# Kernel tuning notes

Measured on AMD Instinct MI355X. Metric: run time of the kernel, lower is better.

Reference implementation:

```python
"""Hybrid chunk-causal streaming-encoder block (DEPTH layers).

Per layer (sandwich RMSNorm around every sub-layer):
  x <- x + 1/2 * post(SwiGLU_1(pre(x)))                      macaron half-step FFN
  h  = pre(x)
  one combined input projection of h -> [GLA q,k,v,out-gate,forget low-rank | pool input | memory query | 3 branch gates]
  A: gated linear attention (GLA), chunkwise recurrence over 64-frame chunks; every frame of chunk c reads the
     decayed state at the end of chunk c (chunk-causal)
  B: multi-scale trailing mean pooling (windows 2/4/8/16 on 4 channel groups, cumulative-sum form) minus token,
     per-group linear map, per-channel scale
  C: 4-head cross-attention into 256 RMS-normed memory tokens
  each branch -> own projection to D_MODEL, merged by per-channel sigmoid gates from h, one output projection
  x <- x + post(merged)
  x <- x + 1/2 * post(SwiGLU_2(pre(x)))                      macaron half-step FFN
  x <- RMSNorm(x)                                             block-final norm (Conformer style)
Inputs: x (BATCH, SEQ, D_MODEL), mem (BATCH, MEM_LEN, D_MODEL), per-layer params with leading DEPTH axis.
Output: (BATCH, SEQ, D_MODEL).
"""
import jax, jax.numpy as jnp
from jax import lax
import numpy as np

D_MODEL = 1024
BATCH = 8
SEQ = 4096
DEPTH = 1

CHUNK = 64
MEM_LEN = 256
GLA_HEADS = 4
GLA_DK = D_MODEL // 2
GLA_DV = D_MODEL
GLA_HDK = GLA_DK // GLA_HEADS
GLA_HDV = GLA_DV // GLA_HEADS
GLA_GATE_RANK = 16
GLA_GATE_TEMP = 16.0
POOL_WINDOWS = (2, 4, 8, 16)
POOL_GROUPS = len(POOL_WINDOWS)
POOL_WIDTH = D_MODEL // 2
POOL_GROUP_DIM = POOL_WIDTH // POOL_GROUPS
XA_HEADS = 4
XA_HEAD_DIM = 128
XA_WIDTH = XA_HEADS * XA_HEAD_DIM
N_BRANCH = 3
D_FF = 2816
EPS = 1e-6

IN_SPLITS = (GLA_DK, GLA_DK, GLA_DV, GLA_DV, GLA_GATE_RANK, POOL_WIDTH, XA_WIDTH, N_BRANCH * D_MODEL)
IN_WIDTH = sum(IN_SPLITS)


def rms_norm(x, g):
    xf = x.astype(jnp.float32)
    y = xf * lax.rsqrt(jnp.mean(xf * xf, axis=-1, keepdims=True) + EPS)
    return (y * g.astype(jnp.float32)).astype(x.dtype)


def swiglu(h, w_in, w_out):
    a, b = jnp.split(h @ w_in, 2, axis=-1)
    return (jax.nn.silu(a) * b) @ w_out


def gla_chunked(q, k, v, log_a):
    """q, k, log_a: (B, S, H, HDK); v: (B, S, H, HDV) -> (B, S, H*HDV).
    State S_c = diag(exp(sum log_a over chunk c)) S_{c-1} + sum_s (k_s * exp(b_end - b_s))^T v_s;
    every frame of chunk c outputs q_t S_c."""
    B, S = q.shape[0], q.shape[1]
    nc = S // CHUNK

    def to_chunks(t):
        return t.reshape(B, nc, CHUNK, GLA_HEADS, t.shape[-1]).transpose(1, 0, 3, 2, 4)

    qc, kc, vc = to_chunks(q), to_chunks(k), to_chunks(v)
    b = jnp.cumsum(to_chunks(log_a.astype(jnp.float32)), axis=3)
    b_end = b[:, :, :, -1:, :]
    kt = (kc.astype(jnp.float32) * jnp.exp(b_end - b)).astype(v.dtype)
    decay = jnp.exp(b_end[:, :, :, 0, :]).astype(v.dtype)

    def step(state, inp):
        q_c, k_c, v_c, d_c = inp
        state = d_c[..., None] * state + jnp.einsum('bhck,bhcv->bhkv', k_c, v_c)
        o = jnp.einsum('bhck,bhkv->bhcv', q_c, state)
        return state, o

    s0 = jnp.zeros((B, GLA_HEADS, GLA_HDK, GLA_HDV), v.dtype)
    _, o = lax.scan(step, s0, (qc, kt, vc, decay))
    return o.transpose(1, 0, 3, 2, 4).reshape(B, S, GLA_DV)


def multiscale_pool(p, w_pool, pool_scale):
    """p: (B, S, POOL_WIDTH). Group g: trailing mean over POOL_WINDOWS[g] frames minus the frame,
    then per-group linear map and per-channel scale."""
    B, S, _ = p.shape
    pg = p.reshape(B, S, POOL_GROUPS, POOL_GROUP_DIM).astype(jnp.float32)
    c0 = jnp.concatenate([jnp.zeros((B, 1, POOL_GROUPS, POOL_GROUP_DIM), jnp.float32),
                          jnp.cumsum(pg, axis=1)], axis=1)
    pos = jnp.arange(1, S + 1, dtype=jnp.float32)
    outs = []
    for g, w in enumerate(POOL_WINDOWS):
        cg = c0[:, :, g]
        lag = jnp.concatenate([jnp.zeros((B, w - 1, POOL_GROUP_DIM), jnp.float32), cg[:, :S + 1 - w]], axis=1)
        cnt = jnp.minimum(pos, float(w))[None, :, None]
        outs.append((cg[:, 1:] - lag) / cnt - pg[:, :, g])
    mixed = jnp.stack(outs, axis=2).astype(p.dtype)
    y = jnp.einsum('bsgc,gcd->bsgd', mixed, w_pool).reshape(B, S, POOL_WIDTH)
    return y * pool_scale


def memory_cross_attention(xq, mem_n, w_mem_kv):
    """xq: (B, S, XA_WIDTH) queries; mem_n: (B, M, D_MODEL) normed memory -> (B, S, XA_WIDTH)."""
    B, S, _ = xq.shape
    M = mem_n.shape[1]
    q = xq.reshape(B, S, XA_HEADS, XA_HEAD_DIM)
    k, v = jnp.split(mem_n @ w_mem_kv, 2, axis=-1)
    k = k.reshape(B, M, XA_HEADS, XA_HEAD_DIM)
    v = v.reshape(B, M, XA_HEADS, XA_HEAD_DIM)
    s = jnp.einsum('bshd,bmhd->bhsm', q, k).astype(jnp.float32) * (XA_HEAD_DIM ** -0.5)
    pr = jax.nn.softmax(s, axis=-1).astype(v.dtype)
    return jnp.einsum('bhsm,bmhd->bshd', pr, v).reshape(B, S, XA_WIDTH)


def token_mixing(h, mem, w_in, w_fu, b_f, gla_norm_g, w_pool, pool_scale, mem_norm_g, w_mem_kv,
                 w_up_gla, w_up_pool, w_up_xattn, w_o):
    B, S, _ = h.shape
    idx = np.cumsum(IN_SPLITS)[:-1].tolist()
    q, k, v, g_out, f_low, p_in, xq, gates = jnp.split(h @ w_in, idx, axis=-1)
    q = q.reshape(B, S, GLA_HEADS, GLA_HDK) * (GLA_HDK ** -0.5)
    k = k.reshape(B, S, GLA_HEADS, GLA_HDK)
    v = v.reshape(B, S, GLA_HEADS, GLA_HDV)
    f = (f_low @ w_fu + b_f).astype(jnp.float32)
    log_a = (jax.nn.log_sigmoid(f) / GLA_GATE_TEMP).reshape(B, S, GLA_HEADS, GLA_HDK)
    o = gla_chunked(q, k, v, log_a).reshape(B, S, GLA_HEADS, GLA_HDV)
    o = rms_norm(o, gla_norm_g.reshape(GLA_HEADS, GLA_HDV)).reshape(B, S, GLA_DV)
    y_a = (o * jax.nn.silu(g_out)) @ w_up_gla
    y_b = multiscale_pool(p_in, w_pool, pool_scale) @ w_up_pool
    y_c = memory_cross_attention(xq, rms_norm(mem, mem_norm_g), w_mem_kv) @ w_up_xattn
    gt = jax.nn.sigmoid(gates.reshape(B, S, N_BRANCH, D_MODEL))
    merged = gt[:, :, 0] * y_a + gt[:, :, 1] * y_b + gt[:, :, 2] * y_c
    return merged @ w_o


def setup_inputs(seed: int = 0) -> dict:
    key = jax.random.key(seed)
    ks = jax.random.split(key, 32)
    L = DEPTH

    def dense(k, shape, fan_in):
        return jax.random.normal(k, shape, jnp.float32) * (fan_in ** -0.5)

    def gain(k, n):
        return 1.0 + 0.02 * jax.random.normal(k, (L, n), jnp.float32)

    return {
        "x": jax.random.normal(ks[0], (BATCH, SEQ, D_MODEL), jnp.float32),
        "mem": jax.random.normal(ks[1], (BATCH, MEM_LEN, D_MODEL), jnp.float32),
        "ffn1_pre_g": gain(ks[2], D_MODEL),
        "ffn1_w_in": dense(ks[3], (L, D_MODEL, 2 * D_FF), D_MODEL),
        "ffn1_w_out": dense(ks[4], (L, D_FF, D_MODEL), D_FF),
        "ffn1_post_g": gain(ks[5], D_MODEL),
        "mix_pre_g": gain(ks[6], D_MODEL),
        "w_in": dense(ks[7], (L, D_MODEL, IN_WIDTH), D_MODEL),
        "w_fu": dense(ks[8], (L, GLA_GATE_RANK, GLA_DK), GLA_GATE_RANK),
        "b_f": 0.1 * jax.random.normal(ks[9], (L, GLA_DK), jnp.float32),
        "gla_norm_g": gain(ks[10], GLA_DV),
        "w_pool": dense(ks[11], (L, POOL_GROUPS, POOL_GROUP_DIM, POOL_GROUP_DIM), POOL_GROUP_DIM),
        "pool_scale": gain(ks[12], POOL_WIDTH),
        "mem_norm_g": gain(ks[13], D_MODEL),
        "w_mem_kv": dense(ks[14], (L, D_MODEL, 2 * XA_WIDTH), D_MODEL),
        "w_up_gla": dense(ks[15], (L, GLA_DV, D_MODEL), GLA_DV),
        "w_up_pool": dense(ks[16], (L, POOL_WIDTH, D_MODEL), POOL_WIDTH),
        "w_up_xattn": dense(ks[17], (L, XA_WIDTH, D_MODEL), XA_WIDTH),
        "w_o": dense(ks[18], (L, D_MODEL, D_MODEL), D_MODEL),
        "mix_post_g": gain(ks[19], D_MODEL),
        "ffn2_pre_g": gain(ks[20], D_MODEL),
        "ffn2_w_in": dense(ks[21], (L, D_MODEL, 2 * D_FF), D_MODEL),
        "ffn2_w_out": dense(ks[22], (L, D_FF, D_MODEL), D_FF),
        "ffn2_post_g": gain(ks[23], D_MODEL),
        "final_g": gain(ks[24], D_MODEL),
    }


def reference(x, mem, ffn1_pre_g, ffn1_w_in, ffn1_w_out, ffn1_post_g, mix_pre_g, w_in, w_fu, b_f,
              gla_norm_g, w_pool, pool_scale, mem_norm_g, w_mem_kv, w_up_gla, w_up_pool, w_up_xattn,
              w_o, mix_post_g, ffn2_pre_g, ffn2_w_in, ffn2_w_out, ffn2_post_g, final_g):
    for l in range(DEPTH):
        x = x + 0.5 * rms_norm(swiglu(rms_norm(x, ffn1_pre_g[l]), ffn1_w_in[l], ffn1_w_out[l]), ffn1_post_g[l])
        h = rms_norm(x, mix_pre_g[l])
        y = token_mixing(h, mem, w_in[l], w_fu[l], b_f[l], gla_norm_g[l], w_pool[l], pool_scale[l],
                         mem_norm_g[l], w_mem_kv[l], w_up_gla[l], w_up_pool[l], w_up_xattn[l], w_o[l])
        x = x + rms_norm(y, mix_post_g[l])
        x = x + 0.5 * rms_norm(swiglu(rms_norm(x, ffn2_pre_g[l]), ffn2_w_in[l], ffn2_w_out[l]), ffn2_post_g[l])
        x = rms_norm(x, final_g[l])
    return x
```

## Files before the change

### kernel.hip

```cpp
#include <hip/hip_runtime.h>
#include <hip/hip_cooperative_groups.h>
#include <cstdio>
#include <cstdint>
#define MK_MODE 0
namespace pg8 {
#define PG8_LAS __attribute__((address_space(3)))
typedef unsigned short bf16_t;
typedef short bf16x8 __attribute__((ext_vector_type(8)));
typedef float f32x4 __attribute__((ext_vector_type(4)));
typedef unsigned u32x4 __attribute__((ext_vector_type(4)));
constexpr int BM = 256, BK = 64, HALF = 128, HTB = HALF * BK * 2  , STAGE_BYTES = 8 * HTB, NXCD = 8, WGM = 8;

__host__ __device__ __forceinline__ int lds_byte(int r, int c) { const int st = (r >> 4) * 2 + (c >> 5), rr = r & 15, cc = c & 31, ob = rr * 64 + cc * 2; return st * 1024 + (ob ^ (((ob >> 9) & 1) << 5)); }
__host__ __device__ __forceinline__ void stage_rc(int b, int& R, int& C) { const int st = b / 1024, sb = b % 1024, swz = sb ^ (((sb >> 9) & 1) << 5); R = (st >> 1) * 16 + swz / 64; C = (st & 1) * 32 + (swz % 64) / 2; }
__host__ __device__ __forceinline__ int perm32(int rho) { const int n = rho >> 4, i = rho & 15; return 8 * (i >> 2) + 4 * n + (i & 3); }

struct Unit { int pm, pn; };
struct Gemm { const bf16_t* A; const bf16_t* Bt; int M, N, K; };

struct StaticOrder {
    int nM, nN, nwg, G, c;
    __host__ __device__ void init(int M, int N, int G_, int c_) { nM = M / BM; nN = N / BM; nwg = nM * nN; G = G_; c = c_; }
    __host__ __device__ bool next(int i, Unit& u) const {
        const long L = (long)i * G + c; if (L >= nwg) return false;
        int wgid = (int)L; { const int q = nwg / NXCD, r = nwg % NXCD, xcd = wgid % NXCD, off = wgid / NXCD; wgid = (xcd < r ? xcd * (q + 1) : r * (q + 1) + (xcd - r) * q) + off; }
        const int nig = WGM * nN, gid = wgid / nig, fm = gid * WGM, gsz = (nM - fm) < WGM ? (nM - fm) : WGM;
        u.pm = fm + ((wgid % nig) % gsz); u.pn = (wgid % nig) / gsz; return true;
    }
    __device__ __forceinline__ void a_ready(const Unit&) const {}
    __device__ __forceinline__ void done(const Unit&) const {}
};


template <class Epi, class Sched, bool ALIGN_EPI = false, bool SP2 = false>
__device__ __forceinline__ void gemm_phase(PG8_LAS unsigned char* lds, const Gemm g, const Sched& S, const Epi& E) {
    const int tid = threadIdx.x, wid = __builtin_amdgcn_readfirstlane(tid >> 6), lane = tid & 63, wr = wid >> 2, wc = wid & 3, fr = lane & 15, fq = lane >> 4;
    const int K = g.K, nt = K / BK;
    unsigned voffA[2], voffB[2];
#pragma unroll
    for (int i = 0; i < 2; ++i) { int R, C; stage_rc(tid * 16 + i * 8192, R, C); const int Rb = Epi::PERM ? ((R & ~31) + perm32(R & 31)) : R;
        voffA[i] = (unsigned)(R * K + C) * 2u; voffB[i] = (unsigned)(Rb * K + C) * 2u; }
    const size_t kstep = (size_t)(BK * 2);
    const size_t hstep = (size_t)HALF * K * 2;
    const size_t tstep = 2 * hstep;
    const unsigned ldsw = (unsigned)wid * 1024u;
    const int aoff = lds_byte(wr * 64 + fr, fq * 8), boff = lds_byte(wc * 32 + fr, fq * 8);
#define PG8_SA(b, h) (((b) * 2 + (h)) * HTB)
#define PG8_SB(b, h) ((4 + (b) * 2 + (h)) * HTB)
#define PG8_STAGE(bufoff, gbase, voff) do { _Pragma("unroll") for (int _i = 0; _i < 2; ++_i) \
        __builtin_amdgcn_global_load_lds((const unsigned*)((const char*)(gbase) + (voff)[_i]), (PG8_LAS unsigned*)(lds + (bufoff) + ldsw + _i * 8192), 16, 0, 0); } while (0)
#define PG8_LDA(dst, b, h) do { _Pragma("unroll") for (int m = 0; m < 4; ++m) _Pragma("unroll") for (int k = 0; k < 2; ++k) dst[m][k] = *(const PG8_LAS bf16x8*)(lds + PG8_SA(b, h) + aoff + m * 2048 + k * 1024); } while (0)
#define PG8_LDB(dst, b, h) do { _Pragma("unroll") for (int n = 0; n < 2; ++n) _Pragma("unroll") for (int k = 0; k < 2; ++k) dst[n][k] = *(const PG8_LAS bf16x8*)(lds + PG8_SB(b, h) + boff + n * 2048 + k * 1024); } while (0)
#define PG8_MMA(ai, bj, At, Bt) do { __builtin_amdgcn_s_setprio(1); _Pragma("unroll") for (int m = 0; m < 4; ++m) _Pragma("unroll") for (int n = 0; n < 2; ++n) _Pragma("unroll") for (int k = 0; k < 2; ++k) \
        acc[ai][bj][m][n] = __builtin_amdgcn_mfma_f32_16x16x32_bf16(Bt[n][k], At[m][k], acc[ai][bj][m][n], 0, 0, 0); __builtin_amdgcn_s_setprio(0); } while (0)
#define PG8_WAIT_V(n) asm volatile("s_waitcnt vmcnt(" #n ")" ::: "memory")
#define PG8_WAIT_L(n) asm volatile("s_waitcnt lgkmcnt(" #n ")" ::: "memory")
#define PG8_BAR __builtin_amdgcn_s_barrier()
#define PG8_SCHED __builtin_amdgcn_sched_barrier(0)
    Unit cur, nxt; int ui = 0;
    if (!S.next(0, cur)) return;
    f32x4 acc[2][2][4][2];
#pragma unroll
    for (int a = 0; a < 2; ++a)
#pragma unroll
        for (int b = 0; b < 2; ++b)
#pragma unroll
            for (int m = 0; m < 4; ++m)
#pragma unroll
                for (int n = 0; n < 2; ++n) acc[a][b][m][n] = (f32x4){0.f, 0.f, 0.f, 0.f};
    bf16x8 At[4][2], B0[2][2], B1[2][2];
    const char* cA = (const char*)g.A + (size_t)cur.pm * tstep; const char* cB = (const char*)g.Bt + (size_t)cur.pn * tstep;
    S.a_ready(cur);
    if constexpr (SP2) {
        PG8_STAGE(PG8_SB(0, 0), cB, voffB); PG8_STAGE(PG8_SB(0, 1), cB + hstep, voffB); PG8_STAGE(PG8_SA(0, 0), cA, voffA); PG8_STAGE(PG8_SA(0, 1), cA + hstep, voffA);
        if (wr == 1) PG8_BAR;
        PG8_WAIT_V(2); PG8_BAR;
        PG8_STAGE(PG8_SB(1, 0), cB + kstep, voffB); PG8_STAGE(PG8_SA(1, 0), cA + kstep, voffA); PG8_STAGE(PG8_SB(1, 1), cB + hstep + kstep, voffB);
        PG8_WAIT_V(6); PG8_BAR;
    } else {
        PG8_STAGE(PG8_SB(0, 0), cB, voffB); PG8_STAGE(PG8_SA(0, 0), cA, voffA); PG8_STAGE(PG8_SB(0, 1), cB + hstep, voffB); PG8_STAGE(PG8_SA(0, 1), cA + hstep, voffA);
        if (wr == 1) PG8_BAR;
        PG8_WAIT_V(4); PG8_BAR;
        PG8_STAGE(PG8_SB(1, 0), cB + kstep, voffB); PG8_STAGE(PG8_SA(1, 0), cA + kstep, voffA); PG8_STAGE(PG8_SB(1, 1), cB + hstep + kstep, voffB);
        PG8_WAIT_V(6); PG8_BAR;
    }
    for (;;) {
        const bool has_next = S.next(ui + 1, nxt);
        const char* nA = has_next ? (const char*)g.A + (size_t)nxt.pm * tstep : cA; const char* nB = has_next ? (const char*)g.Bt + (size_t)nxt.pn * tstep : cB;
        for (int t = 0; t < nt; t += 2) {
            const bool last = (t == nt - 2);
            if constexpr (Epi::KHOOK) { if (Epi::is_hook(t)) E.khook(acc, cur, t, wr, wc, fr, fq); }
            const char* a1 = cA + (size_t)(t + 1) * kstep;
            const char* a2 = last ? nA : cA + (size_t)(t + 2) * kstep; const char* b2 = last ? nB : cB + (size_t)(t + 2) * kstep;
            const char* a3 = a2 + kstep; const char* b3 = b2 + kstep;
            if (last && has_next) S.a_ready(nxt);
            if constexpr (SP2) {
            PG8_LDB(B0, 0, 0); PG8_LDB(B1, 0, 1); PG8_SCHED; PG8_LDA(At, 0, 0); PG8_STAGE(PG8_SA(1, 1), a1 + hstep, voffA);
            PG8_WAIT_V(8); PG8_WAIT_L(0); PG8_BAR; PG8_MMA(0, 0, At, B0); PG8_MMA(0, 1, At, B1); PG8_BAR; PG8_SCHED;
            PG8_LDA(At, 0, 1); PG8_STAGE(PG8_SB(0, 0), b2, voffB); PG8_STAGE(PG8_SB(0, 1), b2 + hstep, voffB); PG8_STAGE(PG8_SA(0, 0), a2, voffA);
            PG8_WAIT_V(8); PG8_WAIT_L(0); PG8_BAR; PG8_MMA(1, 0, At, B0); PG8_MMA(1, 1, At, B1); PG8_BAR; PG8_SCHED;
            PG8_LDB(B0, 1, 0); PG8_LDB(B1, 1, 1); PG8_SCHED; PG8_LDA(At, 1, 0); PG8_STAGE(PG8_SA(0, 1), a2 + hstep, voffA);
            PG8_WAIT_V(8); PG8_WAIT_L(0); PG8_BAR; PG8_MMA(0, 0, At, B0); PG8_MMA(0, 1, At, B1); PG8_BAR; PG8_SCHED;
            PG8_LDA(At, 1, 1); PG8_STAGE(PG8_SB(1, 0), b3, voffB); PG8_STAGE(PG8_SB(1, 1), b3 + hstep, voffB); PG8_STAGE(PG8_SA(1, 0), a3, voffA);
            PG8_WAIT_V(8); PG8_WAIT_L(0); PG8_BAR; PG8_MMA(1, 0, At, B0); PG8_MMA(1, 1, At, B1); PG8_BAR; PG8_SCHED;
            } else {
            PG8_LDB(B0, 0, 0); PG8_SCHED; PG8_LDA(At, 0, 0); PG8_STAGE(PG8_SA(1, 1), a1 + hstep, voffA);
            PG8_WAIT_L(8); PG8_BAR; PG8_WAIT_L(0); PG8_MMA(0, 0, At, B0); PG8_BAR; PG8_SCHED;
            PG8_LDB(B1, 0, 1); PG8_STAGE(PG8_SB(0, 0), b2, voffB);
            PG8_BAR; PG8_WAIT_L(0); PG8_MMA(0, 1, At, B1); PG8_BAR;
            PG8_LDA(At, 0, 1); PG8_STAGE(PG8_SA(0, 0), a2, voffA);
            PG8_BAR; PG8_WAIT_L(0); PG8_MMA(1, 0, At, B0); PG8_BAR; PG8_SCHED;
            PG8_STAGE(PG8_SB(0, 1), b2 + hstep, voffB);
            PG8_WAIT_V(6); PG8_BAR; PG8_MMA(1, 1, At, B1); PG8_BAR;
            PG8_LDB(B0, 1, 0); PG8_SCHED; PG8_LDA(At, 1, 0); PG8_STAGE(PG8_SA(0, 1), a2 + hstep, voffA);
            PG8_WAIT_L(8); PG8_BAR; PG8_WAIT_L(0); PG8_MMA(0, 0, At, B0); PG8_BAR; PG8_SCHED;
            PG8_LDB(B1, 1, 1); PG8_STAGE(PG8_SB(1, 0), b3, voffB);
            PG8_BAR; PG8_WAIT_L(0); PG8_MMA(0, 1, At, B1); PG8_BAR;
            PG8_LDA(At, 1, 1); PG8_STAGE(PG8_SA(1, 0), a3, voffA);
            PG8_BAR; PG8_WAIT_L(0); PG8_MMA(1, 0, At, B0); PG8_BAR; PG8_SCHED;
            PG8_STAGE(PG8_SB(1, 1), b3 + hstep, voffB);
            PG8_WAIT_V(6); PG8_BAR; PG8_MMA(1, 1, At, B1); PG8_BAR;
            }
        }
        if constexpr (ALIGN_EPI) { if (wr == 0) PG8_BAR; }
        asm volatile("s_nop 7\n\ts_nop 7\n\ts_nop 7" ::: "memory");
        if constexpr (!Epi::AFTER_DRAIN) { E(acc, cur, wr, wc, fr, fq); S.done(cur); }
        if (!has_next) break;
#pragma unroll
        for (int a = 0; a < 2; ++a)
#pragma unroll
            for (int b = 0; b < 2; ++b)
#pragma unroll
                for (int m = 0; m < 4; ++m)
#pragma unroll
                    for (int n = 0; n < 2; ++n) acc[a][b][m][n] = (f32x4){0.f, 0.f, 0.f, 0.f};
        cur = nxt; cA = nA; cB = nB; ++ui;
        if constexpr (ALIGN_EPI) { if (wr == 1) PG8_BAR; }
    }
    PG8_WAIT_V(0);
    if constexpr (!ALIGN_EPI) { if (wr == 0) PG8_BAR; }
    PG8_BAR;
    if constexpr (Epi::AFTER_DRAIN) { E.fused(acc, cur, wr, wc, fr, fq, lds, wid, lane); S.done(cur); }
#undef PG8_SA
#undef PG8_SB
#undef PG8_STAGE
#undef PG8_LDA
#undef PG8_LDB
#undef PG8_MMA
#undef PG8_WAIT_V
#undef PG8_WAIT_L
#undef PG8_BAR
#undef PG8_SCHED
}
}
namespace mk {
#define LAS __attribute__((address_space(3)))
typedef unsigned short bf16_t;
typedef short bf16x8 __attribute__((ext_vector_type(8)));
typedef short s16x4 __attribute__((ext_vector_type(4)));
typedef float f32x4 __attribute__((ext_vector_type(4)));
typedef float f32x16 __attribute__((ext_vector_type(16)));
typedef unsigned u32x4 __attribute__((ext_vector_type(4)));
typedef unsigned u32x2 __attribute__((ext_vector_type(2)));
using pg8::Unit;

constexpr int T = 32768, D = 1024, FF = 2816, NB = 8, SEQ = 4096;
constexpr float EPS = 1e-6f, LOG2E = 1.4426950408889634f, LN2 = 0.6931471805599453f;
constexpr float QSCALE = 0.08838834764831845f, XSCALE = 0.08838834764831845f * 1.4426950408889634f;
constexpr size_t MiB = 1u << 20;
constexpr size_t WS_CTL = 0, CTL_BYTES = 65536;
constexpr size_t WS_FLOW = 1 * MiB;
constexpr size_t WS_DEC = 2 * MiB;
constexpr size_t WS_OSS = 3 * MiB;
constexpr size_t WS_MEMN = 11 * MiB;
constexpr size_t WS_KM = 15 * MiB;
constexpr size_t WS_VMT = 17 * MiB;
constexpr size_t WS_WFU = 19 * MiB;
constexpr size_t WS_WF = 19 * MiB + 65536;
constexpr size_t WS_W1A = 20 * MiB, WS_W1B = 31 * MiB + 512 * 1024, WS_W2A = 37 * MiB + 512 * 1024, WS_W2B = 48 * MiB + 512 * 1024;
constexpr size_t WS_WIN = 54 * MiB + 512 * 1024, WS_WUP = 69 * MiB, WS_WO = 73 * MiB, WS_WMKV = 75 * MiB, WS_WPOOL = 77 * MiB;
constexpr size_t WS_HN = 78 * MiB;
constexpr size_t WS_M = 142 * MiB;
constexpr size_t WS_Q = WS_M, WS_KT = WS_M + 32 * MiB, WS_VT = WS_M + 64 * MiB, WS_PIN = WS_M + 128 * MiB, WS_XQ = WS_M + 160 * MiB;
constexpr size_t WS_A2 = 334 * MiB;
constexpr size_t WS_END = 462 * MiB;
static_assert(WS_W1A + (size_t)5632 * 1024 * 2 <= WS_W1B && WS_W1B + (size_t)1024 * 2816 * 2 <= WS_W2A && WS_W2A + (size_t)5632 * 1024 * 2 <= WS_W2B &&
              WS_W2B + (size_t)1024 * 2816 * 2 <= WS_WIN && WS_WIN + (size_t)7168 * 1024 * 2 <= WS_WUP && WS_WUP + (size_t)1024 * 2048 * 2 <= WS_WO && WS_WPOOL + 131072 <= WS_HN, "ws map");

constexpr int LDS_BYTES = 163840;
constexpr int LDSCTL_OFF = 131072;
constexpr int CW_BAR = 4096;
constexpr int NTHREADS = 512;

__device__ __forceinline__ unsigned cvt_pk_bf16(float lo, float hi) { unsigned r; asm volatile("s_nop 0\n\tv_cvt_pk_bf16_f32 %0, %1, %2" : "=v"(r) : "v"(lo), "v"(hi)); return r; }
typedef __bf16 bf16x2_t __attribute__((ext_vector_type(2)));
typedef float f32x2_t __attribute__((ext_vector_type(2)));
__device__ __forceinline__ unsigned cvt_pk_bf16_c(float lo, float hi) { const f32x2_t v = {lo, hi}; return __builtin_bit_cast(unsigned, __builtin_convertvector(v, bf16x2_t)); }
__device__ __forceinline__ float bflo(unsigned w) { return __uint_as_float(w << 16); }
__device__ __forceinline__ float bfhi(unsigned w) { return __uint_as_float(w & 0xffff0000u); }
__device__ __forceinline__ float ex2(float x) { return __builtin_amdgcn_exp2f(x); }
__device__ __forceinline__ float rcp(float x) { return __builtin_amdgcn_rcpf(x); }
__device__ __forceinline__ float silu(float a) { return a * rcp(1.f + ex2(-a * LOG2E)); }
__device__ __forceinline__ float sigm(float a) { return rcp(1.f + ex2(-a * LOG2E)); }
__device__ __forceinline__ float add_xor16(float x) { const unsigned u = __float_as_uint(x); const auto r = __builtin_amdgcn_permlane16_swap(u, u, false, false); return __uint_as_float(r[0]) + __uint_as_float(r[1]); }
__device__ __forceinline__ float add_xor32(float x) { const unsigned u = __float_as_uint(x); const auto r = __builtin_amdgcn_permlane32_swap(u, u, false, false); return __uint_as_float(r[0]) + __uint_as_float(r[1]); }
__device__ __forceinline__ float wave_sum(float v) {
#pragma unroll
    for (int o = 1; o < 64; o <<= 1) v += __shfl_xor(v, o);
    return v;
}
__device__ __forceinline__ bf16x8 ld16(const bf16_t* p) { return *(const bf16x8*)p; }
__device__ __forceinline__ bf16x8 cat8(s16x4 a, s16x4 b) { return __builtin_shufflevector(a, b, 0, 1, 2, 3, 4, 5, 6, 7); }
__device__ __forceinline__ bf16x8 as_bf16x8(u32x4 w) { return __builtin_bit_cast(bf16x8, w); }
__device__ __forceinline__ f32x4 mfma16(bf16x8 a, bf16x8 b, f32x4 c) { return __builtin_amdgcn_mfma_f32_16x16x32_bf16(a, b, c, 0, 0, 0); }
__device__ __forceinline__ f32x16 mfma32(bf16x8 a, bf16x8 b, f32x16 c) { return __builtin_amdgcn_mfma_f32_32x32x16_bf16(a, b, c, 0, 0, 0); }
template <int N> __device__ __forceinline__ float row_shr(float x) {
    return __int_as_float(__builtin_amdgcn_update_dpp(0, __float_as_int(x), 0x110 + N, 0xf, 0xf, true));
}

typedef f32x4 Acc[2][2][4][2];

struct EpiYbf {
    static constexpr bool PERM = true, AFTER_DRAIN = false, KHOOK = false; static constexpr int KH0 = -1, KH1 = -1;
    bf16_t* Yb;
    __device__ __forceinline__ void operator()(Acc& acc, const Unit& u, int wr, int wc, int fr, int fq) const {
        const int row0 = u.pm * 256 + wr * 64 + fr, col0 = u.pn * 256 + wc * 32 + 8 * fq;
#pragma unroll
        for (int ai = 0; ai < 2; ++ai)
#pragma unroll
            for (int m = 0; m < 4; ++m)
#pragma unroll
                for (int bj = 0; bj < 2; ++bj) { const f32x4 a0 = acc[ai][bj][m][0], a1 = acc[ai][bj][m][1];
                    u32x4 w; w.x = cvt_pk_bf16(a0[0], a0[1]); w.y = cvt_pk_bf16(a0[2], a0[3]); w.z = cvt_pk_bf16(a1[0], a1[1]); w.w = cvt_pk_bf16(a1[2], a1[3]);
                    *(u32x4*)(Yb + (size_t)(row0 + ai * 128 + m * 16) * 1024 + col0 + bj * 128) = w; }
    }
};
struct EpiSwiglu {
    static constexpr bool PERM = true, AFTER_DRAIN = false, KHOOK = false; static constexpr int KH0 = -1, KH1 = -1;
    bf16_t* G;
    __device__ __forceinline__ void operator()(Acc& acc, const Unit& u, int wr, int wc, int fr, int fq) const {
        const int row0 = u.pm * 256 + wr * 64 + fr, col0 = u.pn * 128 + wc * 32 + 8 * fq;
#pragma unroll
        for (int ai = 0; ai < 2; ++ai)
#pragma unroll
            for (int m = 0; m < 4; ++m) {
                const f32x4 a0 = acc[ai][0][m][0], a1 = acc[ai][0][m][1], b0 = acc[ai][1][m][0], b1 = acc[ai][1][m][1];
                u32x4 w;
                w.x = cvt_pk_bf16(silu(a0[0]) * b0[0], silu(a0[1]) * b0[1]); w.y = cvt_pk_bf16(silu(a0[2]) * b0[2], silu(a0[3]) * b0[3]);
                w.z = cvt_pk_bf16(silu(a1[0]) * b1[0], silu(a1[1]) * b1[1]); w.w = cvt_pk_bf16(silu(a1[2]) * b1[2], silu(a1[3]) * b1[3]);
                *(u32x4*)(G + (size_t)(row0 + ai * 128 + m * 16) * FF + col0) = w;
            }
    }
};
struct EpiGates {
    static constexpr bool PERM = true, AFTER_DRAIN = false, KHOOK = false; static constexpr int KH0 = -1, KH1 = -1;
    bf16_t* GT;
    __device__ __forceinline__ void operator()(Acc& acc, const Unit& u, int wr, int wc, int fr, int fq) const {
        const int row0 = u.pm * 256 + wr * 64 + fr, col0 = u.pn * 256 + wc * 32 + 8 * fq;
#pragma unroll
        for (int ai = 0; ai < 2; ++ai)
#pragma unroll
            for (int m = 0; m < 4; ++m)
#pragma unroll
                for (int bj = 0; bj < 2; ++bj) {
                    const f32x4 a0 = acc[ai][bj][m][0], a1 = acc[ai][bj][m][1];
                    float v[8];
#pragma unroll
                    for (int j = 0; j < 4; ++j) { v[j] = fmaxf(sigm(a0[j]), 1e-20f); v[4 + j] = fmaxf(sigm(a1[j]), 1e-20f); }
                    u32x4 w; w.x = cvt_pk_bf16(v[0], v[1]); w.y = cvt_pk_bf16(v[2], v[3]); w.z = cvt_pk_bf16(v[4], v[5]); w.w = cvt_pk_bf16(v[6], v[7]);
                    *(u32x4*)(GT + (size_t)(row0 + ai * 128 + m * 16) * 3072 + col0 + bj * 128) = w;
                }
    }
};
struct EpiMerge {
    static constexpr bool PERM = true, AFTER_DRAIN = false, KHOOK = true; static constexpr int KH0 = 16, KH1 = 24;
    static __device__ __forceinline__ bool is_hook(int t) { return t == 4 || t == 8 || t == 12 || t == 16 || t == 24; }
    const bf16_t* GT; bf16_t* MG; const float* RR;
    __device__ __forceinline__ void khook(Acc& acc, const Unit& u, int t, int wr, int wc, int fr, int fq) const {
        int ofr = fr, ofq = fq; asm volatile("" : "+v"(ofr), "+v"(ofq));
        {
            const unsigned rbase = ((unsigned)(u.pm * 256 + wr * 64 + ofr) * 4u + (unsigned)(t >= 16 ? 3 : (t >> 2) - 1)) * 4u;
            if (t != 24) {
                const char* rb = (const char*)RR;
                float f[2][4];
#pragma unroll
                for (int ai = 0; ai < 2; ++ai)
#pragma unroll
                    for (int m = 0; m < 4; ++m) f[ai][m] = *(const float*)(rb + rbase + (unsigned)((ai * 128 + m * 16) * 16));
#pragma unroll
                for (int ai = 0; ai < 2; ++ai)
#pragma unroll
                    for (int m = 0; m < 4; ++m)
#pragma unroll
                        for (int bj = 0; bj < 2; ++bj) { acc[ai][bj][m][0] *= f[ai][m]; acc[ai][bj][m][1] *= f[ai][m]; }
                asm volatile("" ::: "memory");
            }
            if (t < 16) return;
        }
        const unsigned off0 = ((unsigned)(u.pm * 256 + wr * 64 + ofr) * 3072u + (unsigned)(u.pn * 256 + wc * 32 + 8 * ofq) + (t == 16 ? 0u : 1024u)) * 2u;
        const char* gb = (const char*)GT;
#pragma unroll
        for (int ai = 0; ai < 2; ++ai)
#pragma unroll
            for (int m = 0; m < 4; ++m)
#pragma unroll
                for (int bj = 0; bj < 2; ++bj) {
                    const unsigned o = off0 + (unsigned)((ai * 128 + m * 16) * 3072 + bj * 128) * 2u;
                    const u32x4 nu = *(const u32x4*)(gb + o), de = *(const u32x4*)(gb + o + 2048u);
                    f32x4& a0 = acc[ai][bj][m][0]; f32x4& a1 = acc[ai][bj][m][1];
                    a0[0] *= bflo(nu.x) * rcp(bflo(de.x)); a0[1] *= bfhi(nu.x) * rcp(bfhi(de.x)); a0[2] *= bflo(nu.y) * rcp(bflo(de.y)); a0[3] *= bfhi(nu.y) * rcp(bfhi(de.y));
                    a1[0] *= bflo(nu.z) * rcp(bflo(de.z)); a1[1] *= bfhi(nu.z) * rcp(bfhi(de.z)); a1[2] *= bflo(nu.w) * rcp(bflo(de.w)); a1[3] *= bfhi(nu.w) * rcp(bfhi(de.w));
                    asm volatile("" ::: "memory"); }
    }
    __device__ __forceinline__ void operator()(Acc& acc, const Unit& u, int wr, int wc, int fr, int fq) const {
        int ofr = fr, ofq = fq; asm volatile("" : "+v"(ofr), "+v"(ofq));
        const unsigned r0 = (unsigned)(u.pm * 256 + wr * 64 + ofr), c0 = (unsigned)(u.pn * 256 + wc * 32 + 8 * ofq);
        const char* gb = (const char*)GT; char* mb = (char*)MG;
#pragma unroll
        for (int ai = 0; ai < 2; ++ai)
#pragma unroll
            for (int m = 0; m < 4; ++m)
#pragma unroll
                for (int bj = 0; bj < 2; ++bj) {
                    const unsigned r = r0 + (unsigned)(ai * 128 + m * 16), cc = c0 + (unsigned)(bj * 128);
                    const u32x4 gc = *(const u32x4*)(gb + (r * 3072u + 2048u + cc) * 2u);
                    const f32x4 a0 = acc[ai][bj][m][0], a1 = acc[ai][bj][m][1];
                    u32x4 w;
                    w.x = cvt_pk_bf16(a0[0] * bflo(gc.x), a0[1] * bfhi(gc.x)); w.y = cvt_pk_bf16(a0[2] * bflo(gc.y), a0[3] * bfhi(gc.y));
                    w.z = cvt_pk_bf16(a1[0] * bflo(gc.z), a1[1] * bfhi(gc.z)); w.w = cvt_pk_bf16(a1[2] * bflo(gc.w), a1[3] * bfhi(gc.w));
                    *(u32x4*)(mb + (r * 1024u + cc) * 2u) = w;
                    asm volatile("" ::: "memory"); }
    }
};
struct EpiInProj {
    static constexpr bool PERM = true, AFTER_DRAIN = false, KHOOK = false; static constexpr int KH0 = -1, KH1 = -1;
    bf16_t *Q, *KT, *VT, *A2, *PIN, *XQ; float* DEC; const bf16_t *FLOW, *WFU; const float* b_f;
    template <bool SILU> __device__ __forceinline__ void plain(Acc& acc, const Unit& u, int wr, int wc, int fr, int fq, bf16_t* dst, int ld, int colbase, float sc) const {
        const int row0 = u.pm * 256 + wr * 64 + fr, col0 = colbase + wc * 32 + 8 * fq;
#pragma unroll
        for (int ai = 0; ai < 2; ++ai)
#pragma unroll
            for (int m = 0; m < 4; ++m)
#pragma unroll
                for (int bj = 0; bj < 2; ++bj) {
                    const f32x4 a0 = acc[ai][bj][m][0], a1 = acc[ai][bj][m][1];
                    float v[8];
#pragma unroll
                    for (int j = 0; j < 4; ++j) { v[j] = SILU ? silu(a0[j]) : a0[j] * sc; v[4 + j] = SILU ? silu(a1[j]) : a1[j] * sc; }
                    u32x4 w; w.x = cvt_pk_bf16(v[0], v[1]); w.y = cvt_pk_bf16(v[2], v[3]); w.z = cvt_pk_bf16(v[4], v[5]); w.w = cvt_pk_bf16(v[6], v[7]);
                    *(u32x4*)(dst + (size_t)(row0 + ai * 128 + m * 16) * ld + col0 + bj * 128) = w;
                }
    }
    __device__ __forceinline__ void vtile(Acc& acc, const Unit& u, int wr, int wc, int fr, int fq) const {
        const int h = u.pn - 4;
#pragma unroll
        for (int ai = 0; ai < 2; ++ai) {
            const int t0 = u.pm * 256 + ai * 128 + wr * 64, b = t0 >> 12, c = (t0 >> 6) & 63;
            bf16_t* base = VT + (size_t)((b * 4 + h) * 64 + c) * 256 * 64;
#pragma unroll
            for (int m = 0; m < 4; ++m) { const int s = 16 * m + fr;
#pragma unroll
                for (int bj = 0; bj < 2; ++bj)
#pragma unroll
                    for (int n = 0; n < 2; ++n) { const int vv = bj * 128 + wc * 32 + 8 * fq + 4 * n; const f32x4 a = acc[ai][bj][m][n];
                        const unsigned w0 = cvt_pk_bf16(a[0], a[1]), w1 = cvt_pk_bf16(a[2], a[3]);
                        base[(vv + 0) * 64 + s] = (bf16_t)(w0 & 0xffffu); base[(vv + 1) * 64 + s] = (bf16_t)(w0 >> 16);
                        base[(vv + 2) * 64 + s] = (bf16_t)(w1 & 0xffffu); base[(vv + 3) * 64 + s] = (bf16_t)(w1 >> 16); } }
        }
    }
    __device__ __forceinline__ void ktile(Acc& acc, const Unit& u, int wr, int wc, int fr, int fq) const {
        const int lane = threadIdx.x & 63;
        const bf16x8 zero8 = (bf16x8){0, 0, 0, 0, 0, 0, 0, 0};
#pragma unroll
        for (int ai = 0; ai < 2; ++ai) {
            const int t0 = u.pm * 256 + ai * 128 + wr * 64, b = t0 >> 12, c = (t0 >> 6) & 63;
            bf16x8 ff[4];
#pragma unroll
            for (int m = 0; m < 4; ++m) ff[m] = (fq < 2) ? ld16(FLOW + (size_t)(t0 + 16 * m + fr) * 16 + 8 * fq) : zero8;
#pragma unroll
            for (int bj = 0; bj < 2; ++bj) {
                const int h = (u.pn - 2) * 2 + bj;
                bf16_t* ktb = KT + (size_t)((b * 4 + h) * 64 + c) * 128 * 64;
#pragma unroll
                for (int n = 0; n < 2; ++n) {
                    const int cw = h * 128 + wc * 32 + 8 * (fr >> 2) + 4 * n + (fr & 3);
                    const bf16x8 wf = (fq < 2) ? ld16(WFU + (size_t)cw * 16 + 8 * fq) : zero8;
                    const int kk = wc * 32 + 8 * fq + 4 * n;
                    const f32x4 bias = *(const f32x4*)(b_f + h * 128 + kk);
                    f32x4 la[4];
#pragma unroll
                    for (int m = 0; m < 4; ++m) { f32x4 f = mfma16(wf, ff[m], (f32x4){0.f, 0.f, 0.f, 0.f});
#pragma unroll
                        for (int j = 0; j < 4; ++j) { const float x = f[j] + bias[j]; const float e = ex2(-fabsf(x) * LOG2E);
                            la[m][j] = (fminf(x, 0.f) - __log2f(1.f + e) * LN2) * (1.f / 16.f); } }
                    f32x4 run = (f32x4){0.f, 0.f, 0.f, 0.f};
#pragma unroll
                    for (int m = 0; m < 4; ++m)
#pragma unroll
                        for (int j = 0; j < 4; ++j) { float x = la[m][j];
                            x += row_shr<1>(x); x += row_shr<2>(x); x += row_shr<4>(x); x += row_shr<8>(x);
                            const float tot = __shfl(x, lane | 15);
                            la[m][j] = x + run[j]; run[j] += tot; }
#pragma unroll
                    for (int m = 0; m < 4; ++m) { const int s = 16 * m + fr; const f32x4 a = acc[ai][bj][m][n];
                        const unsigned w0 = cvt_pk_bf16(a[0] * ex2((run[0] - la[m][0]) * LOG2E), a[1] * ex2((run[1] - la[m][1]) * LOG2E));
                        const unsigned w1 = cvt_pk_bf16(a[2] * ex2((run[2] - la[m][2]) * LOG2E), a[3] * ex2((run[3] - la[m][3]) * LOG2E));
                        ktb[(kk + 0) * 64 + s] = (bf16_t)(w0 & 0xffffu); ktb[(kk + 1) * 64 + s] = (bf16_t)(w0 >> 16);
                        ktb[(kk + 2) * 64 + s] = (bf16_t)(w1 & 0xffffu); ktb[(kk + 3) * 64 + s] = (bf16_t)(w1 >> 16); }
                    if (fr == 0) *(f32x4*)(DEC + (size_t)(b * 64 + c) * 512 + h * 128 + kk) = (f32x4){ex2(run[0] * LOG2E), ex2(run[1] * LOG2E), ex2(run[2] * LOG2E), ex2(run[3] * LOG2E)};
                }
            }
        }
    }
    __device__ __forceinline__ void operator()(Acc& acc, const Unit& u, int wr, int wc, int fr, int fq) const {
        const int pn = u.pn;
        if (pn < 2) plain<false>(acc, u, wr, wc, fr, fq, Q, 512, pn * 256, QSCALE);
        else if (pn < 4) ktile(acc, u, wr, wc, fr, fq);
        else if (pn < 8) vtile(acc, u, wr, wc, fr, fq);
        else if (pn < 12) plain<true>(acc, u, wr, wc, fr, fq, A2, 2048, (pn - 8) * 256, 1.f);
        else if (pn < 14) plain<false>(acc, u, wr, wc, fr, fq, PIN, 512, (pn - 12) * 256, 1.f);
        else plain<false>(acc, u, wr, wc, fr, fq, XQ, 512, (pn - 14) * 256, XSCALE);
    }
};

struct Row { f32x4 v[4]; };
__device__ __forceinline__ Row ld_row(const float* p, int lane) { Row r; const float* q = p + 8 * lane;
    r.v[0] = *(const f32x4*)q; r.v[1] = *(const f32x4*)(q + 4); r.v[2] = *(const f32x4*)(q + 512); r.v[3] = *(const f32x4*)(q + 516); return r; }
__device__ __forceinline__ Row ld_row_nt(const float* p, int lane) { Row r; const f32x4* q = (const f32x4*)(p + 8 * lane);
    r.v[0] = __builtin_nontemporal_load(q); r.v[1] = __builtin_nontemporal_load(q + 1); r.v[2] = __builtin_nontemporal_load(q + 128); r.v[3] = __builtin_nontemporal_load(q + 129); return r; }
__device__ __forceinline__ void st_row(float* p, int lane, const Row& r) { float* q = p + 8 * lane;
    *(f32x4*)q = r.v[0]; *(f32x4*)(q + 4) = r.v[1]; *(f32x4*)(q + 512) = r.v[2]; *(f32x4*)(q + 516) = r.v[3]; }
__device__ __forceinline__ void st_row_nt(float* p, int lane, const Row& r) { f32x4* q = (f32x4*)(p + 8 * lane);
    __builtin_nontemporal_store(r.v[0], q); __builtin_nontemporal_store(r.v[1], q + 1); __builtin_nontemporal_store(r.v[2], q + 128); __builtin_nontemporal_store(r.v[3], q + 129); }
__device__ __forceinline__ Row ld_row_bf(const bf16_t* p, int lane) { Row r; const u32x4 a = __builtin_nontemporal_load((const u32x4*)(p + 8 * lane)), b = __builtin_nontemporal_load((const u32x4*)(p + 512 + 8 * lane));
    r.v[0] = (f32x4){bflo(a.x), bfhi(a.x), bflo(a.y), bfhi(a.y)}; r.v[1] = (f32x4){bflo(a.z), bfhi(a.z), bflo(a.w), bfhi(a.w)};
    r.v[2] = (f32x4){bflo(b.x), bfhi(b.x), bflo(b.y), bfhi(b.y)}; r.v[3] = (f32x4){bflo(b.z), bfhi(b.z), bflo(b.w), bfhi(b.w)}; return r; }
__device__ __forceinline__ float row_ss(const Row& r) { float s = 0.f;
#pragma unroll
    for (int j = 0; j < 4; ++j) s += (r.v[j][0] * r.v[j][0] + r.v[j][1] * r.v[j][1]) + (r.v[j][2] * r.v[j][2] + r.v[j][3] * r.v[j][3]);
    return wave_sum(s); }
__device__ __forceinline__ float rs_of(float ss) { return rsqrtf(ss * (1.f / 1024.f) + EPS); }
__device__ __forceinline__ Row mul_g(const Row& x, float rs, const Row& g) { Row r;
#pragma unroll
    for (int j = 0; j < 4; ++j) r.v[j] = x.v[j] * rs * g.v[j];
    return r; }
__device__ __forceinline__ void st_row_bf(const Row& h, bf16_t* out, int lane, LAS unsigned char* ldsrow) {
    u32x4 a, b; a.x = cvt_pk_bf16(h.v[0][0], h.v[0][1]); a.y = cvt_pk_bf16(h.v[0][2], h.v[0][3]); a.z = cvt_pk_bf16(h.v[1][0], h.v[1][1]); a.w = cvt_pk_bf16(h.v[1][2], h.v[1][3]);
    b.x = cvt_pk_bf16(h.v[2][0], h.v[2][1]); b.y = cvt_pk_bf16(h.v[2][2], h.v[2][3]); b.z = cvt_pk_bf16(h.v[3][0], h.v[3][1]); b.w = cvt_pk_bf16(h.v[3][2], h.v[3][3]);
    *(u32x4*)(out + 8 * lane) = a; *(u32x4*)(out + 512 + 8 * lane) = b;
    if (ldsrow) { *(LAS u32x4*)(ldsrow + 16 * lane) = a; *(LAS u32x4*)(ldsrow + 1024 + 16 * lane) = b; }
}

__device__ __forceinline__ void st_row_bf_nt(const Row& h, bf16_t* out, int lane) {
    u32x4 a, b; a.x = cvt_pk_bf16(h.v[0][0], h.v[0][1]); a.y = cvt_pk_bf16(h.v[0][2], h.v[0][3]); a.z = cvt_pk_bf16(h.v[1][0], h.v[1][1]); a.w = cvt_pk_bf16(h.v[1][2], h.v[1][3]);
    b.x = cvt_pk_bf16(h.v[2][0], h.v[2][1]); b.y = cvt_pk_bf16(h.v[2][2], h.v[2][3]); b.z = cvt_pk_bf16(h.v[3][0], h.v[3][1]); b.w = cvt_pk_bf16(h.v[3][2], h.v[3][3]);
    __builtin_nontemporal_store(a, (u32x4*)(out + 8 * lane)); __builtin_nontemporal_store(b, (u32x4*)(out + 512 + 8 * lane));
}

__device__ __forceinline__ unsigned pk2(float lo, float hi) { return cvt_pk_bf16(lo, hi); }
__device__ __forceinline__ void transpose_item(const float* W, int ldw, int k0, int ns0, bf16_t* WT, int ldt, int dr0, int dk0, LAS float* scr, int lane) {
    f32x4 v[8];
#pragma unroll
    for (int i = 0; i < 8; ++i) { const int kk = (lane >> 3) + 8 * i; v[i] = *(const f32x4*)(W + (size_t)(k0 + kk) * ldw + ns0 + 4 * (lane & 7)); }
#pragma unroll
    for (int i = 0; i < 8; ++i) { const int kk = (lane >> 3) + 8 * i; LAS float* q = scr + kk * 33 + 4 * (lane & 7); q[0] = v[i][0]; q[1] = v[i][1]; q[2] = v[i][2]; q[3] = v[i][3]; }
    asm volatile("s_waitcnt lgkmcnt(0)" ::: "memory");
    const int c = lane & 7;
#pragma unroll
    for (int j = 0; j < 4; ++j) { const int n = (lane >> 3) + 8 * j; const LAS float* s = scr + (8 * c) * 33 + n;
        u32x4 o; o.x = pk2(s[0 * 33], s[1 * 33]); o.y = pk2(s[2 * 33], s[3 * 33]); o.z = pk2(s[4 * 33], s[5 * 33]); o.w = pk2(s[6 * 33], s[7 * 33]);
        *(u32x4*)(WT + (size_t)(dr0 + n) * ldt + dk0 + 8 * c) = o; }
    asm volatile("s_waitcnt lgkmcnt(0)" ::: "memory");
}

struct Ptrs {
    const float* in[25]; float* out; unsigned char* ws; int ph_lo, ph_hi;
};
enum { I_X = 0, I_MEM, I_F1G, I_F1WI, I_F1WO, I_F1PG, I_MIXG, I_WIN, I_WFU, I_BF, I_GLAG, I_WPOOL, I_PSCALE, I_MEMG, I_WMKV, I_WUPG, I_WUPP, I_WUPX, I_WO, I_MIXPG, I_F2G, I_F2WI, I_F2WO, I_F2PG, I_FING };

__device__ __forceinline__ void p0_prologue(const Ptrs& P, LAS unsigned char* lds, int wave, int lane) {
    unsigned char* ws = P.ws;
    LAS float* scr = (LAS float*)(lds + wave * 16384);
    const int gw = blockIdx.x * 8 + wave, NGW = gridDim.x * 8;
    constexpr int I_FA = 16 * 176, I_FB = 44 * 32, I_IN = 16 * 224, I_UG = 16 * 32, I_UP = 8 * 32, I_SQ = 16 * 32, I_PL = 32;
    constexpr int NITEMS = 2 * (I_FA + I_FB) + I_IN + I_UG + 2 * I_UP + 2 * I_SQ + I_PL;
    for (int it = gw; it < NITEMS; it += NGW) {
        int r = it;
#pragma unroll
        for (int f = 0; f < 2; ++f) {
            if (r >= 0 && r < I_FA) { const int kb = r / 176, nb = r % 176, c = 32 * nb; const int dr = c < FF ? 256 * (c / 128) + (c % 128) : 256 * ((c - FF) / 128) + 128 + ((c - FF) % 128);
                transpose_item(P.in[f ? I_F2WI : I_F1WI], 2 * FF, 64 * kb, c, (bf16_t*)(ws + (f ? WS_W2A : WS_W1A)), 1024, dr, 64 * kb, scr, lane); r = -1; }
            if (r >= 0) r -= I_FA;
            if (r >= 0 && r < I_FB) { const int kb = r / 32, nb = r % 32;
                transpose_item(P.in[f ? I_F2WO : I_F1WO], 1024, 64 * kb, 32 * nb, (bf16_t*)(ws + (f ? WS_W2B : WS_W1B)), FF, 32 * nb, 64 * kb, scr, lane); r = -1; }
            if (r >= 0) r -= I_FB;
        }
        if (r < 0) continue;
        if (r < I_IN) { const int kb = r / 224, nb = r % 224, dr = 32 * nb, sc = dr < 3072 ? dr : dr + 16;
            transpose_item(P.in[I_WIN], 7184, 64 * kb, sc, (bf16_t*)(ws + WS_WIN), 1024, dr, 64 * kb, scr, lane); continue; } r -= I_IN;
        if (r < I_UG) { const int kb = r / 32, nb = r % 32; transpose_item(P.in[I_WUPG], 1024, 64 * kb, 32 * nb, (bf16_t*)(ws + WS_WUP), 2048, 32 * nb, 64 * kb, scr, lane); continue; } r -= I_UG;
        if (r < I_UP) { const int kb = r / 32, nb = r % 32; transpose_item(P.in[I_WUPP], 1024, 64 * kb, 32 * nb, (bf16_t*)(ws + WS_WUP), 2048, 32 * nb, 1024 + 64 * kb, scr, lane); continue; } r -= I_UP;
        if (r < I_UP) { const int kb = r / 32, nb = r % 32; transpose_item(P.in[I_WUPX], 1024, 64 * kb, 32 * nb, (bf16_t*)(ws + WS_WUP), 2048, 32 * nb, 1536 + 64 * kb, scr, lane); continue; } r -= I_UP;
        if (r < I_SQ) { const int kb = r / 32, nb = r % 32; transpose_item(P.in[I_WO], 1024, 64 * kb, 32 * nb, (bf16_t*)(ws + WS_WO), 1024, 32 * nb, 64 * kb, scr, lane); continue; } r -= I_SQ;
        if (r < I_SQ) { const int kb = r / 32, nb = r % 32; transpose_item(P.in[I_WMKV], 1024, 64 * kb, 32 * nb, (bf16_t*)(ws + WS_WMKV), 1024, 32 * nb, 64 * kb, scr, lane); continue; } r -= I_SQ;
        { const int g = r / 8, q = r % 8, kb = q / 4, nb = q % 4;
          transpose_item(P.in[I_WPOOL] + g * 16384, 128, 64 * kb, 32 * nb, (bf16_t*)(ws + WS_WPOOL) + g * 16384, 128, 32 * nb, 64 * kb, scr, lane); }
    }
    { const int gt = blockIdx.x * NTHREADS + threadIdx.x, NT = gridDim.x * NTHREADS;
      bf16_t* WF = (bf16_t*)(ws + WS_WF); bf16_t* WFU = (bf16_t*)(ws + WS_WFU);
      for (int i = gt; i < 16384; i += NT) { const int n = i >> 10, k = i & 1023; WF[i] = (bf16_t)(cvt_pk_bf16(P.in[I_WIN][(size_t)k * 7184 + 3072 + n], 0.f) & 0xffffu); }
      for (int i = gt; i < 8192; i += NT) { const int c = i >> 4, r = i & 15; WFU[i] = (bf16_t)(cvt_pk_bf16(P.in[I_WFU][r * 512 + c], 0.f) & 0xffffu); } }
    bf16_t* HN = (bf16_t*)(ws + WS_HN); bf16_t* MEMN = (bf16_t*)(ws + WS_MEMN);
    for (int m = gw; m < T + 2048; m += NGW) {
        if (m < T) { const Row x = ld_row_nt(P.in[I_X] + (size_t)m * 1024, lane); st_row_bf(mul_g(x, rs_of(row_ss(x)), ld_row(P.in[I_F1G], lane)), HN + (size_t)m * 1024, lane, (LAS unsigned char*)nullptr); }
        else { const int mm = m - T; const Row x = ld_row(P.in[I_MEM] + (size_t)mm * 1024, lane); st_row_bf(mul_g(x, rs_of(row_ss(x)), ld_row(P.in[I_MEMG], lane)), MEMN + (size_t)mm * 1024, lane, (LAS unsigned char*)nullptr); }
    }
}

constexpr int MKV_PITCH = 144, MKV_A = 64 * MKV_PITCH, MKV_STAGE = 192 * MKV_PITCH;
__device__ __forceinline__ void memkv_tile(const Ptrs& P, LAS unsigned char* lds, int wave, int lane) {
    unsigned char* ws = P.ws;
    const bf16_t* MEMN = (const bf16_t*)(ws + WS_MEMN); const bf16_t* W = (const bf16_t*)(ws + WS_WMKV);
    bf16_t* KM = (bf16_t*)(ws + WS_KM); bf16_t* VMT = (bf16_t*)(ws + WS_VMT);
    const int li = lane & 31, hh = lane >> 5, tid = threadIdx.x;
    for (int tile = blockIdx.x; tile < 256; tile += gridDim.x) {
        const int tm = tile >> 3, tn = tile & 7, m0 = 64 * tm + 32 * (wave & 1), n0 = 128 * tn + 32 * (wave >> 1);
        const bf16_t* src[3]; unsigned dst[3];
#pragma unroll
        for (int j = 0; j < 3; ++j) { const int p = tid + 512 * j, row = p >> 3, c16 = p & 7;
            src[j] = (row < 64 ? MEMN + (size_t)(64 * tm + row) * 1024 : W + (size_t)(128 * tn + row - 64) * 1024) + 8 * c16;
            dst[j] = (unsigned)(row * MKV_PITCH + 16 * c16); }
        u32x4 r[3];
#pragma unroll
        for (int j = 0; j < 3; ++j) r[j] = *(const u32x4*)(src[j]);
#pragma unroll
        for (int j = 0; j < 3; ++j) *(LAS u32x4*)(lds + dst[j]) = r[j];
        __syncthreads();
        f32x16 acc; for (int i = 0; i < 16; ++i) acc[i] = 0.f;
        const unsigned ao = (unsigned)((32 * (wave & 1) + li) * MKV_PITCH + 16 * hh), wo = (unsigned)(MKV_A + (32 * (wave >> 1) + li) * MKV_PITCH + 16 * hh);
#pragma unroll 1
        for (int kc = 0; kc < 16; ++kc) {
            LAS unsigned char* cur = lds + (kc & 1) * MKV_STAGE; LAS unsigned char* nxt = lds + ((kc + 1) & 1) * MKV_STAGE;
            if (kc + 1 < 16) {
#pragma unroll
                for (int j = 0; j < 3; ++j) r[j] = *(const u32x4*)(src[j] + 64 * (kc + 1)); }
#pragma unroll
            for (int st = 0; st < 4; ++st) { const bf16x8 af = *(const LAS bf16x8*)(cur + ao + 32 * st), wf = *(const LAS bf16x8*)(cur + wo + 32 * st);
                acc = tn < 4 ? mfma32(wf, af, acc) : mfma32(af, wf, acc); }
            if (kc + 1 < 16) {
#pragma unroll
                for (int j = 0; j < 3; ++j) *(LAS u32x4*)(nxt + dst[j]) = r[j]; }
            __syncthreads();
        }
        if (tn < 4) {
            const int m = m0 + li, b = m >> 8, key = m & 255, h = n0 >> 7;
#pragma unroll
            for (int rr = 0; rr < 4; ++rr) { const int d0 = (n0 & 127) + 8 * rr + 4 * hh;
                u32x2 w; w.x = cvt_pk_bf16_c(acc[4 * rr], acc[4 * rr + 1]); w.y = cvt_pk_bf16_c(acc[4 * rr + 2], acc[4 * rr + 3]);
                *(u32x2*)(KM + ((size_t)((b * 4 + h) * 256 + key)) * 128 + d0) = w; }
        } else {
            const int nn = n0 + li - 512, h = nn >> 7, dv = nn & 127;
#pragma unroll
            for (int rr = 0; rr < 4; ++rr) { const int m = m0 + 8 * rr + 4 * hh, b = m >> 8, key = m & 255;
                u32x2 w; w.x = cvt_pk_bf16_c(acc[4 * rr], acc[4 * rr + 1]); w.y = cvt_pk_bf16_c(acc[4 * rr + 2], acc[4 * rr + 3]);
                *(u32x2*)(VMT + ((size_t)((b * 4 + h) * 128 + dv)) * 256 + key) = w; }
        }
    }
}
constexpr int PR_WF = 0, PR_WFP = 2064, PR_ROWS = 16 * 2064;
struct Row2 { Row y[2], x[2]; };
template <int MODE> __device__ __forceinline__ void row_pass(const Ptrs& P, LAS unsigned char* lds, int wave, int lane) {
    unsigned char* ws = P.ws;
    const bf16_t* Yb = (const bf16_t*)(ws + WS_A2); bf16_t* HN = (bf16_t*)(ws + WS_HN);
    const float* xin = P.in[I_X];
    bf16_t* X1B = (bf16_t*)P.out; bf16_t* X2B = (bf16_t*)(ws + WS_A2 + (size_t)64 * MiB);
    const bf16_t* xb = MODE == 2 ? X1B : X2B;
    const Row gp = ld_row(P.in[MODE == 1 ? I_F1PG : (MODE == 2 ? I_MIXPG : I_F2PG)], lane), gn = ld_row(P.in[MODE == 1 ? I_MIXG : (MODE == 2 ? I_F2G : I_FING)], lane);
    const float sc = MODE == 2 ? 1.0f : 0.5f;
    bf16_t* FLOW = (bf16_t*)(ws + WS_FLOW);
    LAS unsigned char* rimg = lds + PR_ROWS + wave * 4096;
    const int fr = lane & 15, fq = lane >> 4;
    if (MODE == 1) {
        const u32x4* src = (const u32x4*)(ws + WS_WF);
        for (int i = threadIdx.x; i < 2048; i += NTHREADS) *(LAS u32x4*)(lds + PR_WF + (i >> 7) * PR_WFP + 16 * (i & 127)) = src[i];
        __syncthreads();
    }
    const int gw = blockIdx.x * 8 + wave, NGW = gridDim.x * 8, NIT = T / 2;
    Row2 cur, nxt;
#pragma unroll
    for (int i = 0; i < 2; ++i) { const size_t row = (size_t)gw * 2 + i; cur.y[i] = ld_row_bf(Yb + row * 1024, lane); cur.x[i] = MODE == 1 ? ld_row_nt(xin + row * 1024, lane) : ld_row_bf(xb + row * 1024, lane); }
    for (int item = gw; item < NIT; item += NGW) {
        const int ni = item + NGW < NIT ? item + NGW : item;
#pragma unroll
        for (int i = 0; i < 2; ++i) { const size_t row = (size_t)ni * 2 + i; nxt.y[i] = ld_row_bf(Yb + row * 1024, lane); nxt.x[i] = MODE == 1 ? ld_row_nt(xin + row * 1024, lane) : ld_row_bf(xb + row * 1024, lane); }
#pragma unroll
        for (int i = 0; i < 2; ++i) { const size_t row = (size_t)item * 2 + i;
            const float rsy = rs_of(row_ss(cur.y[i])) * sc;
#pragma unroll
            for (int j = 0; j < 4; ++j) cur.x[i].v[j] = cur.x[i].v[j] + cur.y[i].v[j] * rsy * gp.v[j];
            const Row h = mul_g(cur.x[i], rs_of(row_ss(cur.x[i])), gn);
            if (MODE == 3) st_row_nt(P.out + row * 1024, lane, h);
            else { st_row_bf_nt(cur.x[i], (MODE == 1 ? X1B : X2B) + row * 1024, lane); st_row_bf(h, HN + row * 1024, lane, MODE == 1 ? rimg + i * 2048 : (LAS unsigned char*)nullptr); }
        }
        if (MODE == 1) {
            asm volatile("s_waitcnt lgkmcnt(0)" ::: "memory");
            f32x4 a = (f32x4){0.f, 0.f, 0.f, 0.f};
#pragma unroll 8
            for (int s2 = 0; s2 < 32; ++s2) { const int k = 32 * s2 + 8 * fq;
                const bf16x8 hf = *(const LAS bf16x8*)(rimg + (fr & 1) * 2048 + k * 2);
                const bf16x8 wf = *(const LAS bf16x8*)(lds + PR_WF + fr * PR_WFP + k * 2);
                a = mfma16(wf, hf, a); }
            if (fr < 2) { u32x2 o; o.x = cvt_pk_bf16_c(a[0], a[1]); o.y = cvt_pk_bf16_c(a[2], a[3]); *(u32x2*)(FLOW + ((size_t)item * 2 + fr) * 16 + 4 * fq) = o; }
            asm volatile("s_waitcnt lgkmcnt(0)" ::: "memory");
        }
        cur = nxt;
    }
}

constexpr int GSTG = 41472, G_KB = 0, G_QB = 16384, G_VB = 32768, G_DB = 40960;
__device__ __forceinline__ void gla_block(const Ptrs& P, LAS unsigned char* lds, int bh, int vq, int wave, int lane) {
    unsigned char* ws = P.ws;
    const int b = bh >> 2, h = bh & 3, li = lane & 15, g = lane >> 4, vg = wave & 3, th = wave >> 2, j16 = 4 * vq + vg;
    const bf16_t* KTb = (const bf16_t*)(ws + WS_KT) + (size_t)bh * 64 * 8192;
    const bf16_t* Qb = (const bf16_t*)(ws + WS_Q) + (size_t)b * SEQ * 512 + h * 128;
    const bf16_t* VTb = (const bf16_t*)(ws + WS_VT) + ((size_t)bh * 64 * 256 + 64 * vq) * 64;
    const float* DCb = (const float*)(ws + WS_DEC) + (size_t)b * 64 * 512 + h * 128;
    float* OSS = (float*)(ws + WS_OSS);
    const int col = h * 256 + 16 * j16 + 4 * g;
    const f32x4 gn = *(const f32x4*)(P.in[I_GLAG] + col);
    bf16_t* arow = (bf16_t*)(ws + WS_A2) + ((size_t)b * SEQ + 32 * th + li) * 2048 + col;
    unsigned ksrc[2], qsrc[2];
#pragma unroll
    for (int i = 0; i < 2; ++i) { const int q = 2 * wave + i;
        { const int kk = 8 * q + (lane >> 3), lc = (lane & 7) ^ (kk & 7); ksrc[i] = (unsigned)(kk * 64 + lc * 8); }
        { const int t = 4 * q + (lane >> 4), l16 = (lane & 15) ^ (t & 15); qsrc[i] = (unsigned)(t * 512 + l16 * 8); } }
    unsigned vsrc; { const int vr = 8 * wave + (lane >> 3), lc = (lane & 7) ^ (vr & 7); vsrc = (unsigned)(vr * 64 + lc * 8); }
    const unsigned dsrc = (unsigned)((wave & 1) * 64 + lane);
#define GLA_ISSUE(cc, stg) do { const int _c = (cc); LAS unsigned char* _sb = lds + (stg) * GSTG; \
        const bf16_t* _kp = KTb + (size_t)_c * 8192; const bf16_t* _qp = Qb + (size_t)_c * 32768; const bf16_t* _vp = VTb + (size_t)_c * 16384; \
        _Pragma("unroll") for (int _i = 0; _i < 2; ++_i) __builtin_amdgcn_global_load_lds((const unsigned*)(_kp + ksrc[_i]), (LAS unsigned*)(_sb + G_KB + 1024 * (2 * wave + _i)), 16, 0, 0); \
        _Pragma("unroll") for (int _i = 0; _i < 2; ++_i) __builtin_amdgcn_global_load_lds((const unsigned*)(_qp + qsrc[_i]), (LAS unsigned*)(_sb + G_QB + 1024 * (2 * wave + _i)), 16, 0, 0); \
        __builtin_amdgcn_global_load_lds((const unsigned*)(_vp + vsrc), (LAS unsigned*)(_sb + G_VB + 1024 * wave), 16, 0, 0); \
        __builtin_amdgcn_global_load_lds((const unsigned*)(DCb + (size_t)_c * 512 + dsrc), (LAS unsigned*)(_sb + G_DB + (wave & 1) * 256), 4, 0, 0); } while (0)
    const int kx = li & 7;
    unsigned ka[2], va[2], qa[4], qb[4];
#pragma unroll
    for (int st = 0; st < 2; ++st) { ka[st] = (unsigned)(G_KB + li * 128 + (((4 * st + g) ^ kx) * 16)); va[st] = (unsigned)(G_VB + (16 * vg + li) * 128 + (((4 * st + g) ^ kx) * 16)); }
#pragma unroll
    for (int p = 0; p < 4; ++p) { const int ph = (4 * p + (g >> 1)) ^ li; qa[p] = (unsigned)(G_QB + li * 256 + ph * 16 + 8 * (g & 1)); qb[p] = (unsigned)(G_QB + li * 256 + (ph ^ 2) * 16 + 8 * (g & 1)); }
    const unsigned da = (unsigned)(G_DB + 16 * g);
    f32x4 S[8];
#pragma unroll
    for (int m = 0; m < 8; ++m) S[m] = (f32x4){0.f, 0.f, 0.f, 0.f};
    u32x2 oprev[2]; float sprev[2];
    oprev[0] = (u32x2){0u, 0u}; oprev[1] = (u32x2){0u, 0u}; sprev[0] = 0.f; sprev[1] = 0.f;
    u32x2 gA0, gA1, gB0, gB1;
    GLA_ISSUE(0, 0);
    { const bf16_t* gp0 = arow; const bf16_t* gp1 = gp0 + (size_t)16 * 2048;
      asm volatile("global_load_dwordx2 %0, %1, off" : "=v"(gA0) : "v"(gp0) : "memory");
      asm volatile("global_load_dwordx2 %0, %1, off" : "=v"(gA1) : "v"(gp1) : "memory"); }
    GLA_ISSUE(1, 1);
#define GLA_CHUNK(c, CUR0, CUR1, NXT0, NXT1) do { \
        asm volatile("s_waitcnt vmcnt(8)" ::: "memory");              \
        __builtin_amdgcn_s_barrier();                                 \
        asm volatile("" ::: "memory"); \
        if ((c) > 0) {                                                \
            _Pragma("unroll") for (int j = 0; j < 2; ++j) { bf16_t* ap = arow + (size_t)(((c) - 1) * 64 + 16 * j) * 2048; *(u32x2*)ap = oprev[j]; \
                if (g == 0) OSS[(((size_t)b * SEQ + ((c) - 1) * 64 + 32 * th + 16 * j + li) * 4 + h) * 16 + j16] = sprev[j]; } } \
        { const int cg = (c) + 1 < 64 ? (c) + 1 : 63; const bf16_t* gp0 = arow + (size_t)(cg * 64) * 2048; const bf16_t* gp1 = gp0 + (size_t)16 * 2048;     \
          asm volatile("global_load_dwordx2 %0, %1, off" : "=v"(NXT0) : "v"(gp0) : "memory"); \
          asm volatile("global_load_dwordx2 %0, %1, off" : "=v"(NXT1) : "v"(gp1) : "memory"); } \
        { const int cn = (c) + 2 < 64 ? (c) + 2 : 63; const int sn = ((c) + 2) % 3; GLA_ISSUE(cn, sn); } \
        LAS unsigned char* sbp = lds + ((c) % 3) * GSTG; \
        const bf16x8 vf0 = *(const LAS bf16x8*)(sbp + va[0]), vf1 = *(const LAS bf16x8*)(sbp + va[1]); \
        _Pragma("unroll") for (int m = 0; m < 8; ++m) { const f32x4 dc = *(const LAS f32x4*)(sbp + da + m * 64); S[m] = S[m] * dc; \
            S[m] = mfma16(*(const LAS bf16x8*)(sbp + ka[0] + m * 2048), vf0, S[m]); S[m] = mfma16(*(const LAS bf16x8*)(sbp + ka[1] + m * 2048), vf1, S[m]); } \
        bf16x8 sb[4]; \
        _Pragma("unroll") for (int p = 0; p < 4; ++p) { u32x4 w; w.x = cvt_pk_bf16_c(S[2 * p][0], S[2 * p][1]); w.y = cvt_pk_bf16_c(S[2 * p][2], S[2 * p][3]); \
            w.z = cvt_pk_bf16_c(S[2 * p + 1][0], S[2 * p + 1][1]); w.w = cvt_pk_bf16_c(S[2 * p + 1][2], S[2 * p + 1][3]); sb[p] = as_bf16x8(w); } \
        f32x4 o[2]; \
        _Pragma("unroll") for (int j = 0; j < 2; ++j) { const int tt = 2 * th + j; \
            o[j] = (f32x4){0.f, 0.f, 0.f, 0.f}; \
            _Pragma("unroll") for (int p = 0; p < 4; ++p) o[j] = mfma16(sb[p], cat8(*(const LAS s16x4*)(sbp + qa[p] + tt * 4096), *(const LAS s16x4*)(sbp + qb[p] + tt * 4096)), o[j]); } \
        asm volatile("s_waitcnt vmcnt(14)" : "+v"(CUR0), "+v"(CUR1) :: "memory");       \
        __builtin_amdgcn_sched_barrier(0); \
        _Pragma("unroll") for (int j = 0; j < 2; ++j) { const u32x2 gw = j ? CUR1 : CUR0; \
            float ss = (o[j][0] * o[j][0] + o[j][1] * o[j][1]) + (o[j][2] * o[j][2] + o[j][3] * o[j][3]); \
            ss = add_xor16(ss); ss = add_xor32(ss); \
            sprev[j] = ss; \
            oprev[j].x = cvt_pk_bf16(o[j][0] * bflo(gw.x) * gn[0], o[j][1] * bfhi(gw.x) * gn[1]); oprev[j].y = cvt_pk_bf16(o[j][2] * bflo(gw.y) * gn[2], o[j][3] * bfhi(gw.y) * gn[3]); } \
    } while (0)
#pragma unroll 1
    for (int c = 0; c < 64; c += 2) { GLA_CHUNK(c, gA0, gA1, gB0, gB1); GLA_CHUNK(c + 1, gB0, gB1, gA0, gA1); }
#undef GLA_CHUNK
    asm volatile("s_waitcnt vmcnt(0)" ::: "memory");
    __builtin_amdgcn_s_barrier();
    asm volatile("" ::: "memory");
#pragma unroll
    for (int j = 0; j < 2; ++j) { bf16_t* ap = arow + (size_t)(63 * 64 + 16 * j) * 2048; *(u32x2*)ap = oprev[j];
        if (g == 0) OSS[(((size_t)b * SEQ + 63 * 64 + 32 * th + 16 * j + li) * 4 + h) * 16 + j16] = sprev[j]; }
#undef GLA_ISSUE
}
__device__ __forceinline__ void xattn_unit(const Ptrs& P, int b, int h, int t0, int lane) {
    unsigned char* ws = P.ws;
    const bf16_t* XQ = (const bf16_t*)(ws + WS_XQ); bf16_t* A2 = (bf16_t*)(ws + WS_A2);
    const bf16_t* kmb = (const bf16_t*)(ws + WS_KM) + (size_t)(b * 4 + h) * 256 * 128; const bf16_t* vmb = (const bf16_t*)(ws + WS_VMT) + (size_t)(b * 4 + h) * 128 * 256;
    const int li = lane & 31, hh = lane >> 5;
    bf16x8 qf[8];
#pragma unroll
    for (int st = 0; st < 8; ++st) qf[st] = ld16(XQ + (size_t)(t0 + li) * 512 + h * 128 + 16 * st + 8 * hh);
    f32x16 X[8];
#pragma unroll
    for (int kt = 0; kt < 8; ++kt) {
#pragma unroll
        for (int i = 0; i < 16; ++i) X[kt][i] = 0.f;
#pragma unroll
        for (int st = 0; st < 8; ++st) X[kt] = mfma32(ld16(kmb + (size_t)(32 * kt + li) * 128 + 16 * st + 8 * hh), qf[st], X[kt]);
    }
    float mx = -3.0e38f;
#pragma unroll
    for (int kt = 0; kt < 8; ++kt)
#pragma unroll
        for (int i = 0; i < 16; ++i) mx = fmaxf(mx, X[kt][i]);
    mx = fmaxf(mx, __shfl_xor(mx, 32));
    float sum = 0.f;
#pragma unroll
    for (int kt = 0; kt < 8; ++kt)
#pragma unroll
        for (int i = 0; i < 16; ++i) { const float e = ex2(X[kt][i] - mx); X[kt][i] = e; sum += e; }
    sum += __shfl_xor(sum, 32);
    const float inv = 1.f / sum;
    bf16x8 pf[8][2];
#pragma unroll
    for (int kt = 0; kt < 8; ++kt)
#pragma unroll
        for (int s2 = 0; s2 < 2; ++s2) {
            u32x4 w; w.x = cvt_pk_bf16_c(X[kt][8 * s2 + 0], X[kt][8 * s2 + 1]); w.y = cvt_pk_bf16_c(X[kt][8 * s2 + 2], X[kt][8 * s2 + 3]);
            w.z = cvt_pk_bf16_c(X[kt][8 * s2 + 4], X[kt][8 * s2 + 5]); w.w = cvt_pk_bf16_c(X[kt][8 * s2 + 6], X[kt][8 * s2 + 7]);
            pf[kt][s2] = as_bf16x8(w); }
    bf16_t* orow = A2 + (size_t)(t0 + li) * 2048 + 1536 + h * 128 + 4 * hh;
#pragma unroll
    for (int nt = 0; nt < 4; ++nt) {
        f32x16 O;
#pragma unroll
        for (int i = 0; i < 16; ++i) O[i] = 0.f;
        const bf16_t* vr = vmb + (size_t)(32 * nt + li) * 256 + 4 * hh;
#pragma unroll
        for (int kt = 0; kt < 8; ++kt)
#pragma unroll
            for (int s2 = 0; s2 < 2; ++s2) O = mfma32(cat8(*(const s16x4*)(vr + 32 * kt + 16 * s2), *(const s16x4*)(vr + 32 * kt + 16 * s2 + 8)), pf[kt][s2], O);
#pragma unroll
        for (int rr = 0; rr < 4; ++rr) { u32x2 w; w.x = cvt_pk_bf16(O[4 * rr] * inv, O[4 * rr + 1] * inv); w.y = cvt_pk_bf16(O[4 * rr + 2] * inv, O[4 * rr + 3] * inv);
            *(u32x2*)(orow + 32 * nt + 8 * rr) = w; }
        asm volatile("" ::: "memory");
    }
}
__device__ __forceinline__ void xattn_unit_lds(const Ptrs& P, LAS unsigned char* lds, int h, int t0, int lane) {
    unsigned char* ws = P.ws;
    const bf16_t* XQ = (const bf16_t*)(ws + WS_XQ); bf16_t* A2 = (bf16_t*)(ws + WS_A2);
    const int li = lane & 31, hh = lane >> 5;
    bf16x8 qf[8];
#pragma unroll
    for (int st = 0; st < 8; ++st) qf[st] = ld16(XQ + (size_t)(t0 + li) * 512 + h * 128 + 16 * st + 8 * hh);
    f32x16 X[8];
    const unsigned kb = (unsigned)(li * 256), kx = (unsigned)(li & 15);
#pragma unroll
    for (int kt = 0; kt < 8; ++kt) {
#pragma unroll
        for (int i = 0; i < 16; ++i) X[kt][i] = 0.f;
#pragma unroll
        for (int st = 0; st < 8; ++st) X[kt] = mfma32(*(const LAS bf16x8*)(lds + kt * 8192 + kb + (((unsigned)(2 * st + hh) ^ kx) * 16)), qf[st], X[kt]);
    }
    float mx = -3.0e38f;
#pragma unroll
    for (int kt = 0; kt < 8; ++kt)
#pragma unroll
        for (int i = 0; i < 16; ++i) mx = fmaxf(mx, X[kt][i]);
    mx = fmaxf(mx, __shfl_xor(mx, 32));
    float sum = 0.f;
#pragma unroll
    for (int kt = 0; kt < 8; ++kt)
#pragma unroll
        for (int i = 0; i < 16; ++i) { const float e = ex2(X[kt][i] - mx); X[kt][i] = e; sum += e; }
    sum += __shfl_xor(sum, 32);
    const float inv = 1.f / sum;
    bf16x8 pf[8][2];
#pragma unroll
    for (int kt = 0; kt < 8; ++kt)
#pragma unroll
        for (int s2 = 0; s2 < 2; ++s2) {
            u32x4 w; w.x = cvt_pk_bf16_c(X[kt][8 * s2 + 0], X[kt][8 * s2 + 1]); w.y = cvt_pk_bf16_c(X[kt][8 * s2 + 2], X[kt][8 * s2 + 3]);
            w.z = cvt_pk_bf16_c(X[kt][8 * s2 + 4], X[kt][8 * s2 + 5]); w.w = cvt_pk_bf16_c(X[kt][8 * s2 + 6], X[kt][8 * s2 + 7]);
            pf[kt][s2] = as_bf16x8(w); }
    bf16_t* orow = A2 + (size_t)(t0 + li) * 2048 + 1536 + h * 128 + 4 * hh;
    const unsigned vx = (unsigned)li;
#pragma unroll
    for (int nt = 0; nt < 4; ++nt) {
        f32x16 O;
#pragma unroll
        for (int i = 0; i < 16; ++i) O[i] = 0.f;
        const unsigned vb = 65536u + (unsigned)((32 * nt + li) * 512) + 8u * (unsigned)hh;
#pragma unroll
        for (int kt = 0; kt < 8; ++kt)
#pragma unroll
            for (int s2 = 0; s2 < 2; ++s2) { const unsigned c0 = (unsigned)(4 * kt + 2 * s2);
                O = mfma32(cat8(*(const LAS s16x4*)(lds + vb + ((c0 ^ vx) * 16)), *(const LAS s16x4*)(lds + vb + (((c0 + 1) ^ vx) * 16))), pf[kt][s2], O); }
#pragma unroll
        for (int rr = 0; rr < 4; ++rr) { u32x2 w; w.x = cvt_pk_bf16(O[4 * rr] * inv, O[4 * rr + 1] * inv); w.y = cvt_pk_bf16(O[4 * rr + 2] * inv, O[4 * rr + 3] * inv);
            *(u32x2*)(orow + 32 * nt + 8 * rr) = w; }
        asm volatile("" ::: "memory");
    }
}
__device__ __forceinline__ void xattn_task(const Ptrs& P, LAS unsigned char* lds, int bh, int qtr, int wave, int lane) {
    unsigned char* ws = P.ws;
    const bf16_t* kmb = (const bf16_t*)(ws + WS_KM) + (size_t)bh * 256 * 128; const bf16_t* vmb = (const bf16_t*)(ws + WS_VMT) + (size_t)bh * 128 * 256;
    asm volatile("" : "+v"(lane));
#pragma unroll
    for (int i = 0; i < 8; ++i) { const int q = 8 * wave + i;
        const int row = 4 * q + (lane >> 4), lc = (lane & 15) ^ (row & 15);
        __builtin_amdgcn_global_load_lds((const unsigned*)(kmb + (size_t)row * 128 + lc * 8), (LAS unsigned*)(lds + 1024 * q), 16, 0, 0); }
#pragma unroll
    for (int i = 0; i < 8; ++i) { const int q = 8 * wave + i;
        const int row = 2 * q + (lane >> 5), lc = (lane & 31) ^ (row & 31);
        __builtin_amdgcn_global_load_lds((const unsigned*)(vmb + (size_t)row * 256 + lc * 8), (LAS unsigned*)(lds + 65536 + 1024 * q), 16, 0, 0); }
    asm volatile("s_waitcnt vmcnt(0)" ::: "memory");
    __syncthreads();
    const int b = bh >> 2, h = bh & 3;
#pragma unroll 1
    for (int it = 0; it < 4; ++it) { xattn_unit_lds(P, lds, h, b * SEQ + qtr * 1024 + it * 256 + wave * 32, lane); asm volatile("" ::: "memory"); }
    __syncthreads();
}
constexpr int POOL_PITCH = 272, POOL_WSCR = 48 * POOL_PITCH;
template <int G> __device__ __forceinline__ void pool_unit_g(const Ptrs& P, LAS unsigned char* sc, int t0, int lane) {
    constexpr int W = 2 << G, NR = W + 31, NP = NR * 16, NL = (NP + 63) / 64;
    unsigned char* ws = P.ws;
    const bf16_t* PIN = (const bf16_t*)(ws + WS_PIN); const bf16_t* WP = (const bf16_t*)(ws + WS_WPOOL) + G * 16384; bf16_t* A2 = (bf16_t*)(ws + WS_A2);
    const float* pscale = P.in[I_PSCALE] + G * 128;
    const int li = lane & 31, hh = lane >> 5, t = t0 + li, pos = t & (SEQ - 1), cnt = (pos + 1 < W) ? pos + 1 : W;
    const float icnt = 1.f / (float)cnt;
    { const int seq0 = t0 & ~(SEQ - 1);
      u32x4 v[NL];
#pragma unroll
      for (int i = 0; i < NL; ++i) { const int q = lane + 64 * i, j = q >> 4, c = q & 15; int r = t0 - (W - 1) + j; r = r < seq0 ? seq0 : r;
          if (q < NP) v[i] = *(const u32x4*)(PIN + (size_t)r * 512 + G * 128 + 8 * c); }
#pragma unroll
      for (int i = 0; i < NL; ++i) { const int q = lane + 64 * i, j = q >> 4, c = q & 15;
          if (q < NP) *(LAS u32x4*)(sc + j * POOL_PITCH + c * 16) = v[i]; }
      asm volatile("s_waitcnt lgkmcnt(0)" ::: "memory"); }
    f32x16 Dd[4];
#pragma unroll
    for (int nt = 0; nt < 4; ++nt)
#pragma unroll
        for (int i = 0; i < 16; ++i) Dd[nt][i] = 0.f;
    const LAS unsigned char* rowp = sc + (li + W - 1) * POOL_PITCH + 16 * hh;
#pragma unroll
    for (int st = 0; st < 8; ++st) {
        bf16x8 wq[4];
#pragma unroll
        for (int nt = 0; nt < 4; ++nt) wq[nt] = ld16(WP + (size_t)(32 * nt + li) * 128 + 16 * st + 8 * hh);
        float a[8] = {0.f, 0.f, 0.f, 0.f, 0.f, 0.f, 0.f, 0.f};
        const u32x4 own = *(const LAS u32x4*)(rowp + 32 * st);
#pragma unroll
        for (int i = 0; i < W; ++i) { const u32x4 x = *(const LAS u32x4*)(rowp + 32 * st - (i < cnt ? i : 0) * POOL_PITCH); const float wgt = (i < cnt) ? 1.f : 0.f;
            a[0] += wgt * bflo(x.x); a[1] += wgt * bfhi(x.x); a[2] += wgt * bflo(x.y); a[3] += wgt * bfhi(x.y);
            a[4] += wgt * bflo(x.z); a[5] += wgt * bfhi(x.z); a[6] += wgt * bflo(x.w); a[7] += wgt * bfhi(x.w); }
        u32x4 mw;
        mw.x = cvt_pk_bf16(a[0] * icnt - bflo(own.x), a[1] * icnt - bfhi(own.x)); mw.y = cvt_pk_bf16(a[2] * icnt - bflo(own.y), a[3] * icnt - bfhi(own.y));
        mw.z = cvt_pk_bf16(a[4] * icnt - bflo(own.z), a[5] * icnt - bfhi(own.z)); mw.w = cvt_pk_bf16(a[6] * icnt - bflo(own.w), a[7] * icnt - bfhi(own.w));
        asm volatile("s_nop 3" : "+v"(mw));
        const bf16x8 mf = as_bf16x8(mw);
#pragma unroll
        for (int nt = 0; nt < 4; ++nt) Dd[nt] = mfma32(wq[nt], mf, Dd[nt]);
    }
    asm volatile("s_waitcnt lgkmcnt(0)" ::: "memory");
    bf16_t* orow = A2 + (size_t)t * 2048 + 1024 + G * 128 + 4 * hh;
#pragma unroll
    for (int nt = 0; nt < 4; ++nt)
#pragma unroll
        for (int rr = 0; rr < 4; ++rr) { const f32x4 scv = *(const f32x4*)(pscale + 32 * nt + 8 * rr + 4 * hh);
            u32x2 o; o.x = cvt_pk_bf16(Dd[nt][4 * rr] * scv[0], Dd[nt][4 * rr + 1] * scv[1]); o.y = cvt_pk_bf16(Dd[nt][4 * rr + 2] * scv[2], Dd[nt][4 * rr + 3] * scv[3]);
            *(u32x2*)(orow + 32 * nt + 8 * rr) = o; }
}
__device__ __forceinline__ void gla_rfac_rows(const Ptrs& P) {
    const float* OSS = (const float*)(P.ws + WS_OSS); f32x4* RR = (f32x4*)(P.ws + WS_DEC);
    if (threadIdx.x < 128) for (int row = blockIdx.x * 128 + threadIdx.x; row < T; row += gridDim.x * 128) {
        float r[4];
#pragma unroll
        for (int h = 0; h < 4; ++h) { const float* op = OSS + ((size_t)row * 4 + h) * 16;
            const f32x4 s0 = *(const f32x4*)op, s1 = *(const f32x4*)(op + 4), s2 = *(const f32x4*)(op + 8), s3 = *(const f32x4*)(op + 12);
            const f32x4 s = (s0 + s1) + (s2 + s3);
            r[h] = rsqrtf(((s[0] + s[1]) + (s[2] + s[3])) * (1.f / 256.f) + EPS); }
        RR[row] = (f32x4){r[0] / r[1], r[1] / r[2], r[2] / r[3], r[3]};
    }
}

constexpr int CW_QUEUE = 12288;
__device__ __forceinline__ void p5_mixers(const Ptrs& P, LAS unsigned char* lds, int wave, int lane) {
    int gidx;
    if (gridDim.x == 256) { const int bx = (int)blockIdx.x;
        gidx = ((bx >> 3) & 1) == 0 ? (((bx & 7) * 4 + ((bx >> 4) >> 2)) * 4 + ((bx >> 4) & 3)) : -1; }
    else gidx = (int)blockIdx.x < 128 ? (int)blockIdx.x : -1;
    if (gidx >= 0) gla_block(P, lds, gidx >> 2, gidx & 3, wave, lane);
    unsigned* qh = (unsigned*)(P.ws + WS_CTL) + CW_QUEUE;
    for (;;) {
        if (threadIdx.x == 0) *(LAS unsigned*)(lds + LDSCTL_OFF + 512) = __hip_atomic_fetch_add(qh, 1u, __ATOMIC_RELAXED, __HIP_MEMORY_SCOPE_AGENT);
        __syncthreads();
        const unsigned it = *(const LAS unsigned*)(lds + LDSCTL_OFF + 512);
        __syncthreads();
        if (it >= 128u) break;
        xattn_task(P, lds, (int)it >> 2, (int)it & 3, wave, lane);
    }
    asm volatile("" ::: "memory");
#define POOL_LOOP(G) for (;;) { unsigned it = 0; if (lane == 0) it = __hip_atomic_fetch_add(qh + 64 * (1 + G), 1u, __ATOMIC_RELAXED, __HIP_MEMORY_SCOPE_AGENT); \
        it = (unsigned)__builtin_amdgcn_readfirstlane((int)it); if (it >= 1024u) break; pool_unit_g<G>(P, lds + wave * POOL_WSCR, (int)it * 32, lane); } asm volatile("" ::: "memory")
    POOL_LOOP(3); POOL_LOOP(2); POOL_LOOP(1); POOL_LOOP(0);
#undef POOL_LOOP
}
#define XB_TMO      128
#define XB_XCNT(j)  (256  + 64 * (j))
#define XB_XSUB(j)  (1280 + 64 * (j))
#define XB_XGEN(j)  (2304 + 64 * (j))
#define XB_TOP      3328
#define XB_TOPGEN   3392
#define XCD_BAR_WORDS 3456
#define XB_SPIN_CAP (1u << 18)

__device__ __forceinline__ unsigned xb_ld(unsigned* p)              { return __hip_atomic_load(p, __ATOMIC_RELAXED, __HIP_MEMORY_SCOPE_AGENT); }
__device__ __forceinline__ unsigned xb_add(unsigned* p, unsigned v) { return __hip_atomic_fetch_add(p, v, __ATOMIC_RELAXED, __HIP_MEMORY_SCOPE_AGENT); }
__device__ __forceinline__ unsigned xb_xcc_id() { return (unsigned)__builtin_amdgcn_s_getreg((3 << 11) | 20) & 0xFu; }
#define XB_SPIN(cond, bar) do { unsigned _sp = 0; while (cond) { __builtin_amdgcn_s_sleep(1); \
    if ((++_sp & 255u) == 0u) { if (xb_ld(&(bar)[XB_TMO])) break; if (_sp > XB_SPIN_CAP) { atomicAdd(&(bar)[XB_TMO], 1u); break; } } } } while (0)

struct XcdBarrier {
    unsigned* bar; unsigned x;
    volatile LAS unsigned* st;
};

__device__ __forceinline__ XcdBarrier xcd_barrier_post(unsigned* bar, volatile LAS unsigned* st) {
    XcdBarrier b; b.bar = bar; b.x = xb_xcc_id(); b.st = st;
    if (threadIdx.x == 0) (void)xb_add(&bar[XB_XCNT(b.x)], 1u);
    return b;
}
__device__ __forceinline__ void xcd_barrier_complete(unsigned* bar, unsigned x, unsigned& nloc, unsigned& nx) {
    const unsigned G = gridDim.x * gridDim.y * gridDim.z;
    unsigned sum, cnt, mine, sp = 0u;
    for (;;) {
        sum = 0u; cnt = 0u; mine = 0u;
#pragma unroll
        for (unsigned j = 0; j < 16; ++j) { const unsigned c = xb_ld(&bar[XB_XCNT(j)]); sum += c; cnt += (c > 0u) ? 1u : 0u; mine = (j == x) ? c : mine; }
        if (sum == G) break;
        __builtin_amdgcn_s_sleep(1);
        if ((++sp & 255u) == 0u) { if (xb_ld(&bar[XB_TMO])) break; if (sp > XB_SPIN_CAP) { atomicAdd(&bar[XB_TMO], 1u); break; } }
    }
    nloc = mine > 0u ? mine : 1u; nx = cnt > 0u ? cnt : 1u;
}

__device__ __forceinline__ void xcd_barrier(const XcdBarrier& b) {
    asm volatile("s_waitcnt vmcnt(0)" ::: "memory");
    __syncthreads();
    if (threadIdx.x == 0) {
        unsigned* bar = b.bar;
        __builtin_amdgcn_s_waitcnt(0);
        unsigned nloc = b.st[0], nx = b.st[1];
        if (nloc == 0u) { xcd_barrier_complete(bar, b.x, nloc, nx); b.st[0] = nloc; b.st[1] = nx; }
        const unsigned old = xb_add(&bar[XB_XSUB(b.x)], 1u);
        const unsigned gen = old / nloc;
        if (old + 1u == (gen + 1u) * nloc) {
            __builtin_amdgcn_fence(__ATOMIC_RELEASE, "agent");
            asm volatile("s_waitcnt vmcnt(0)" ::: "memory");
            const unsigned og = xb_add(&bar[XB_TOP], 1u);
            const unsigned tg = og / nx;
            if (og + 1u == (tg + 1u) * nx) xb_add(&bar[XB_TOPGEN], 1u);
            else XB_SPIN(xb_ld(&bar[XB_TOPGEN]) == tg, bar);
            __builtin_amdgcn_fence(__ATOMIC_ACQUIRE, "agent");
            xb_add(&bar[XB_XGEN(b.x)], 1u);
            asm volatile("s_waitcnt vmcnt(0)" ::: "memory");
        } else {
            XB_SPIN(xb_ld(&bar[XB_XGEN(b.x)]) == gen, bar);
            __builtin_amdgcn_fence(__ATOMIC_ACQUIRE, "agent");
            asm volatile("s_waitcnt vmcnt(0)" ::: "memory");
        }
    }
    __syncthreads();
}

constexpr int NPHASE = 14;
#ifndef DBL
#define DBL -1
#endif
constexpr int DBL_PHASE = DBL;
__global__ void __launch_bounds__(NTHREADS, 2) fwd(Ptrs P) {
    extern __shared__ __attribute__((aligned(16))) unsigned char lds_raw[];
    LAS unsigned char* lds = (LAS unsigned char*)lds_raw;
    const int tid = threadIdx.x, lane = tid & 63, wave = __builtin_amdgcn_readfirstlane(tid >> 6);
    unsigned char* ws = P.ws;
    cooperative_groups::grid_group grid = cooperative_groups::this_grid();
    const int lo = P.ph_lo, hi = P.ph_hi;
    volatile LAS unsigned* MISC = (volatile LAS unsigned*)(lds + LDSCTL_OFF);
    if (tid < 64) MISC[tid] = 0u;
    __syncthreads();
    XcdBarrier bar = xcd_barrier_post((unsigned*)(ws + WS_CTL) + CW_BAR, MISC + 8);
#define IN(k) (lo <= (k) && (k) < hi)
#define SEAM(k) do { if (IN(k) && IN((k) + 1)) xcd_barrier(bar); } while (0)
    if (lo > hi) grid.sync();
    const int G = gridDim.x, c = blockIdx.x;
    bf16_t* HN = (bf16_t*)(ws + WS_HN); bf16_t* Gb = (bf16_t*)(ws + WS_M); float* Y = (float*)(ws + WS_A2); bf16_t* A2 = (bf16_t*)(ws + WS_A2);
    if (IN(0)) p0_prologue(P, lds, wave, lane);
    if constexpr (DBL_PHASE == 0) { if (IN(0)) { xcd_barrier(bar); p0_prologue(P, lds, wave, lane); } }
    SEAM(0);
    if (IN(1)) { pg8::Gemm g{HN, (const bf16_t*)(ws + WS_W1A), T, 2 * FF, D}; pg8::StaticOrder S; S.init(T, 2 * FF, G, c); EpiSwiglu E{Gb};
        pg8::gemm_phase<EpiSwiglu, pg8::StaticOrder, true, true>(lds, g, S, E); }
    if constexpr (DBL_PHASE == 1) { if (IN(1)) { xcd_barrier(bar); { pg8::Gemm g{HN, (const bf16_t*)(ws + WS_W1A), T, 2 * FF, D}; pg8::StaticOrder S; S.init(T, 2 * FF, G, c); EpiSwiglu E{Gb};
        pg8::gemm_phase<EpiSwiglu, pg8::StaticOrder, true, true>(lds, g, S, E); } } }
    SEAM(1);
    if (IN(2)) { pg8::Gemm g{Gb, (const bf16_t*)(ws + WS_W1B), T, D, FF}; pg8::StaticOrder S; S.init(T, D, G, c); EpiYbf E{(bf16_t*)Y};
        pg8::gemm_phase<EpiYbf, pg8::StaticOrder, true, true>(lds, g, S, E); }
    if constexpr (DBL_PHASE == 2) { if (IN(2)) { xcd_barrier(bar); { pg8::Gemm g{Gb, (const bf16_t*)(ws + WS_W1B), T, D, FF}; pg8::StaticOrder S; S.init(T, D, G, c); EpiYbf E{(bf16_t*)Y};
        pg8::gemm_phase<EpiYbf, pg8::StaticOrder, true, true>(lds, g, S, E); } } }
    SEAM(2);
    if (IN(3)) { memkv_tile(P, lds, wave, lane); row_pass<1>(P, lds, wave, lane); }
    if constexpr (DBL_PHASE == 3) { if (IN(3)) { xcd_barrier(bar); { memkv_tile(P, lds, wave, lane); row_pass<1>(P, lds, wave, lane); } } }
    SEAM(3);
    if (IN(4)) { pg8::Gemm g{HN, (const bf16_t*)(ws + WS_WIN), T, 4096, D}; pg8::StaticOrder S; S.init(T, 4096, G, c);
        EpiInProj E{(bf16_t*)(ws + WS_Q), (bf16_t*)(ws + WS_KT), (bf16_t*)(ws + WS_VT), A2, (bf16_t*)(ws + WS_PIN), (bf16_t*)(ws + WS_XQ), (float*)(ws + WS_DEC),
                    (const bf16_t*)(ws + WS_FLOW), (const bf16_t*)(ws + WS_WFU), P.in[I_BF]};
        pg8::gemm_phase<EpiInProj, pg8::StaticOrder, true, true>(lds, g, S, E); }
    if constexpr (DBL_PHASE == 4) { if (IN(4)) { xcd_barrier(bar); { pg8::Gemm g{HN, (const bf16_t*)(ws + WS_WIN), T, 4096, D}; pg8::StaticOrder S; S.init(T, 4096, G, c);
        EpiInProj E{(bf16_t*)(ws + WS_Q), (bf16_t*)(ws + WS_KT), (bf16_t*)(ws + WS_VT), A2, (bf16_t*)(ws + WS_PIN), (bf16_t*)(ws + WS_XQ), (float*)(ws + WS_DEC),
                    (const bf16_t*)(ws + WS_FLOW), (const bf16_t*)(ws + WS_WFU), P.in[I_BF]};
        pg8::gemm_phase<EpiInProj, pg8::StaticOrder, true, true>(lds, g, S, E); } } }
    SEAM(4);
    if (IN(5)) p5_mixers(P, lds, wave, lane);
    SEAM(5);
    if (IN(7)) { { pg8::Gemm g{HN, (const bf16_t*)(ws + WS_WIN) + (size_t)4096 * 1024, T, 3072, D}; pg8::StaticOrder S; S.init(T, 3072, G, c); EpiGates E{(bf16_t*)(ws + WS_M)};
        pg8::gemm_phase<EpiGates, pg8::StaticOrder, true, true>(lds, g, S, E); }
        gla_rfac_rows(P); }
    SEAM(7);
    if (IN(8)) { pg8::Gemm g{A2, (const bf16_t*)(ws + WS_WUP), T, D, 2048}; pg8::StaticOrder S; S.init(T, D, G, c); EpiMerge E{(const bf16_t*)(ws + WS_M), HN, (const float*)(ws + WS_DEC)};
        pg8::gemm_phase<EpiMerge, pg8::StaticOrder, true, true>(lds, g, S, E); }
    if constexpr (DBL_PHASE == 8) { if (IN(8)) { xcd_barrier(bar); { pg8::Gemm g{A2, (const bf16_t*)(ws + WS_WUP), T, D, 2048}; pg8::StaticOrder S; S.init(T, D, G, c); EpiMerge E{(const bf16_t*)(ws + WS_M), HN, (const float*)(ws + WS_DEC)};
        pg8::gemm_phase<EpiMerge, pg8::StaticOrder, true, true>(lds, g, S, E); } } }
    SEAM(8);
    if (IN(9)) { pg8::Gemm g{HN, (const bf16_t*)(ws + WS_WO), T, D, D}; pg8::StaticOrder S; S.init(T, D, G, c); EpiYbf E{(bf16_t*)Y};
        pg8::gemm_phase<EpiYbf, pg8::StaticOrder, true, true>(lds, g, S, E); }
    if constexpr (DBL_PHASE == 9) { if (IN(9)) { xcd_barrier(bar); { pg8::Gemm g{HN, (const bf16_t*)(ws + WS_WO), T, D, D}; pg8::StaticOrder S; S.init(T, D, G, c); EpiYbf E{(bf16_t*)Y};
        pg8::gemm_phase<EpiYbf, pg8::StaticOrder, true, true>(lds, g, S, E); } } }
    SEAM(9);
    if (IN(10)) row_pass<2>(P, lds, wave, lane);
    SEAM(10);
    if (IN(11)) { pg8::Gemm g{HN, (const bf16_t*)(ws + WS_W2A), T, 2 * FF, D}; pg8::StaticOrder S; S.init(T, 2 * FF, G, c); EpiSwiglu E{Gb};
        pg8::gemm_phase<EpiSwiglu, pg8::StaticOrder, true, true>(lds, g, S, E); }
    if constexpr (DBL_PHASE == 11) { if (IN(11)) { xcd_barrier(bar); { pg8::Gemm g{HN, (const bf16_t*)(ws + WS_W2A), T, 2 * FF, D}; pg8::StaticOrder S; S.init(T, 2 * FF, G, c); EpiSwiglu E{Gb};
        pg8::gemm_phase<EpiSwiglu, pg8::StaticOrder, true, true>(lds, g, S, E); } } }
    SEAM(11);
    if (IN(12)) { pg8::Gemm g{Gb, (const bf16_t*)(ws + WS_W2B), T, D, FF}; pg8::StaticOrder S; S.init(T, D, G, c); EpiYbf E{(bf16_t*)Y};
        pg8::gemm_phase<EpiYbf, pg8::StaticOrder, true, true>(lds, g, S, E); }
    if constexpr (DBL_PHASE == 12) { if (IN(12)) { xcd_barrier(bar); { pg8::Gemm g{Gb, (const bf16_t*)(ws + WS_W2B), T, D, FF}; pg8::StaticOrder S; S.init(T, D, G, c); EpiYbf E{(bf16_t*)Y};
        pg8::gemm_phase<EpiYbf, pg8::StaticOrder, true, true>(lds, g, S, E); } } }
    SEAM(12);
    if (IN(13)) row_pass<3>(P, lds, wave, lane);
#undef IN
#undef SEAM
}
}
#ifndef MK_MODE
#define MK_MODE 0
#endif
#if MK_MODE == 1
namespace dbg {
using mk::bf16_t;
__device__ __forceinline__ float b2f(bf16_t u) { return __uint_as_float((unsigned)u << 16); }
template <class F> __global__ void cmp_k(F f, const float* ref, int ldr, int rows, int cols, float* slot) {
    float d = 0.f, s = 0.f;
    for (size_t i = (size_t)blockIdx.x * 256 + threadIdx.x; i < (size_t)rows * cols; i += (size_t)gridDim.x * 256) {
        const int r = (int)(i / cols), c = (int)(i % cols); const float a = f(r, c), b = ref[(size_t)r * ldr + c]; d += (a - b) * (a - b); s += b * b; }
    for (int o = 32; o > 0; o >>= 1) { d += __shfl_down(d, o); s += __shfl_down(s, o); }
    if ((threadIdx.x & 63) == 0) { atomicAdd(slot, d); atomicAdd(slot + 1, s); }
}
template <class F> inline void cmp(hipStream_t st, F f, const float* ref, int ldr, int rows, int cols, float* slots, int k) {
    hipLaunchKernelGGL(cmp_k<F>, dim3(256), dim3(256), 0, st, f, ref, ldr, rows, cols, slots + 2 * k);
}
__global__ void report(const float* slots, int n, float tol, float* out) {
    if (threadIdx.x == 0 && blockIdx.x == 0) for (int k = 0; k < n; ++k) { const float rv = slots[2 * k] / fmaxf(slots[2 * k + 1], 1e-30f); if (!(rv < tol)) { out[0] = 1000.f * (float)(k + 1); break; } }
}
__global__ void sigm_k(const float* proj, float* o, int R) { const size_t i = (size_t)blockIdx.x * 256 + threadIdx.x; if (i < (size_t)R * 3072) { const size_t t = i / 3072; const int c = (int)(i % 3072); o[i] = nv::sigm_f(proj[t * 7184 + nv::OGT + c]); } }
__global__ void silu_k(const float* proj, float* o, int R) { const size_t i = (size_t)blockIdx.x * 256 + threadIdx.x; if (i < (size_t)R * 1024) { const size_t t = i / 1024; const int c = (int)(i % 1024); o[i] = nv::silu_f(proj[t * 7184 + nv::OG + c]); } }
}
#endif

extern "C" void kernel_launch(void* const* d_in, const int* in_sizes, int n_in, void* d_out, int out_size, void* d_ws, size_t ws_size, hipStream_t stream) {
    static int grid = 0;
    if (grid == 0) {
        if (n_in != 25 || out_size != mk::T * 1024 || ws_size < mk::WS_END) { fprintf(stderr, "kernel_launch: unexpected shapes (n_in %d out %d ws %zu)\n", n_in, out_size, ws_size); grid = -1; return; }
        int dev = 0, cus = 0, per_cu = 0;
        hipGetDevice(&dev); hipDeviceGetAttribute(&cus, hipDeviceAttributeMultiprocessorCount, dev);
        if (hipFuncSetAttribute((const void*)mk::fwd, hipFuncAttributeMaxDynamicSharedMemorySize, mk::LDS_BYTES) != hipSuccess) { fprintf(stderr, "kernel_launch: hipFuncSetAttribute failed\n"); grid = -1; return; }
        hipOccupancyMaxActiveBlocksPerMultiprocessor(&per_cu, (const void*)mk::fwd, mk::NTHREADS, mk::LDS_BYTES);
        if (per_cu < 1) { fprintf(stderr, "kernel_launch: occupancy query says %d blocks/CU\n", per_cu); (void)hipGetLastError(); per_cu = 1; }
        grid = cus;
        if (grid != 256) fprintf(stderr, "kernel_launch: note: %d CUs\n", grid);
    }
    if (grid < 0) return;
    mk::Ptrs p{};
    for (int i = 0; i < 25; ++i) p.in[i] = (const float*)d_in[i];
    p.out = (float*)d_out; p.ws = (unsigned char*)d_ws;
#if MK_MODE == 0
    p.ph_lo = 0; p.ph_hi = mk::NPHASE;
    if (hipMemsetAsync((char*)d_ws + mk::WS_CTL, 0, mk::CTL_BYTES, stream) != hipSuccess) { fprintf(stderr, "kernel_launch: memset failed\n"); return; }
    void* args[] = {&p};
    hipError_t e = hipLaunchCooperativeKernel((const void*)mk::fwd, dim3(grid), dim3(mk::NTHREADS), args, mk::LDS_BYTES, stream);
    if (e != hipSuccess) fprintf(stderr, "kernel_launch: cooperative launch failed: %s\n", hipGetErrorString(e));
#else
    constexpr int BC = 5, R = 512; constexpr size_t row0 = (size_t)BC * 4096;
    unsigned char* ws = (unsigned char*)d_ws;
    hipMemsetAsync(ws + mk::WS_CTL, 0, mk::CTL_BYTES, stream);
    float* slots = (float*)(ws + mk::WS_CTL + 1024);
    nv::Bufs b; const size_t nf = nv::carve(b, (float*)(ws + mk::WS_END), R, 256);
    if (mk::WS_END + nf * 4 > ws_size) { fprintf(stderr, "debug: ws too small (%zu)\n", ws_size); return; }
    auto F = [&](int i) { return (const float*)d_in[i]; };
    auto PH = [&](int k) { p.ph_lo = k; p.ph_hi = k + 1; hipLaunchKernelGGL(mk::fwd, dim3(grid), dim3(mk::NTHREADS), mk::LDS_BYTES, stream, p); };
    using mk::bf16_t; using dbg::b2f;
    const float* x = F(0) + row0 * 1024; float* out = (float*)d_out;
    const bf16_t* HN = (const bf16_t*)(ws + mk::WS_HN); const bf16_t* Gb = (const bf16_t*)(ws + mk::WS_M); const float* Y = (const float*)(ws + mk::WS_A2);
    const bf16_t* A2 = (const bf16_t*)(ws + mk::WS_A2);
    int k = 0;
    PH(0);
    hipLaunchKernelGGL(nv::rmsnorm, dim3(R), dim3(256), 0, stream, x, 1024, F(2), b.h, 1024, 1024);
    dbg::cmp(stream, [=] __device__(int r, int c) { return b2f(HN[(row0 + r) * 1024 + c]); }, b.h, 1024, R, 1024, slots, k++);
    hipLaunchKernelGGL(nv::rmsnorm, dim3(256), dim3(256), 0, stream, F(1) + (size_t)BC * 256 * 1024, 1024, F(13), b.memn, 1024, 1024);
    { const bf16_t* MEMN = (const bf16_t*)(ws + mk::WS_MEMN);
      dbg::cmp(stream, [=] __device__(int r, int c) { return b2f(MEMN[((size_t)BC * 256 + r) * 1024 + c]); }, b.memn, 1024, 256, 1024, slots, k++); }
    PH(1);
    nv::gemm(stream, b.h, 1024, F(3), 5632, b.big, 5632, R, 5632, 1024);
    hipLaunchKernelGGL(nv::swiglu, dim3((R * 2816 + 255) / 256), dim3(256), 0, stream, b.big, b.gg, R, 2816);
    dbg::cmp(stream, [=] __device__(int r, int c) { return b2f(Gb[(row0 + r) * 2816 + c]); }, b.gg, 2816, R, 2816, slots, k++);
    PH(2);
    nv::gemm(stream, b.gg, 2816, F(4), 1024, b.y, 1024, R, 1024, 2816);
    dbg::cmp(stream, [=] __device__(int r, int c) { return Y[(row0 + r) * 1024 + c]; }, b.y, 1024, R, 1024, slots, k++);
    PH(3);
    hipLaunchKernelGGL(nv::resid_norm, dim3(R), dim3(256), 0, stream, x, b.y, F(5), 0.5f, b.xo);
    dbg::cmp(stream, [=] __device__(int r, int c) { return out[(row0 + r) * 1024 + c]; }, b.xo, 1024, R, 1024, slots, k++);
    hipLaunchKernelGGL(nv::rmsnorm, dim3(R), dim3(256), 0, stream, b.xo, 1024, F(6), b.h, 1024, 1024);
    dbg::cmp(stream, [=] __device__(int r, int c) { return b2f(HN[(row0 + r) * 1024 + c]); }, b.h, 1024, R, 1024, slots, k++);
    nv::gemm(stream, b.h, 1024, F(7), 7184, b.big, 7184, R, 7184, 1024);
    { const bf16_t* FLOW = (const bf16_t*)(ws + mk::WS_FLOW);
      dbg::cmp(stream, [=] __device__(int r, int c) { return b2f(FLOW[(row0 + r) * 16 + c]); }, b.big + nv::OF, 7184, R, 16, slots, k++); }
    nv::gemm(stream, b.memn, 1024, F(14), 1024, b.kv, 1024, 256, 1024, 1024);
    { const bf16_t* KM = (const bf16_t*)(ws + mk::WS_KM); const bf16_t* VMT = (const bf16_t*)(ws + mk::WS_VMT);
      dbg::cmp(stream, [=] __device__(int r, int c) { return b2f(KM[((size_t)(BC * 4 + (c >> 7)) * 256 + r) * 128 + (c & 127)]); }, b.kv, 1024, 256, 512, slots, k++);
      dbg::cmp(stream, [=] __device__(int r, int c) { return b2f(VMT[((size_t)(BC * 4 + (c >> 7)) * 128 + (c & 127)) * 256 + r]); }, b.kv + 512, 1024, 256, 512, slots, k++); }
    PH(4);
    hipLaunchKernelGGL(nv::gla_prep, dim3((R / 64 * 512 + 255) / 256), dim3(256), 0, stream, b.big, F(8), F(9), b.kt, b.dec, R);
    { const bf16_t* Q = (const bf16_t*)(ws + mk::WS_Q); const bf16_t* KT = (const bf16_t*)(ws + mk::WS_KT); const bf16_t* VT = (const bf16_t*)(ws + mk::WS_VT);
      const bf16_t* PIN = (const bf16_t*)(ws + mk::WS_PIN); const bf16_t* XQ = (const bf16_t*)(ws + mk::WS_XQ); const float* DEC = (const float*)(ws + mk::WS_DEC);
      dbg::cmp(stream, [=] __device__(int r, int c) { return b2f(Q[(row0 + r) * 512 + c]) * (1.f / mk::QSCALE); }, b.big + nv::OQ, 7184, R, 512, slots, k++);
      dbg::cmp(stream, [=] __device__(int r, int c) { return b2f(KT[((size_t)((BC * 4 + (c >> 7)) * 64 + (r >> 6)) * 128 + (c & 127)) * 64 + (r & 63)]); }, b.kt, 512, R, 512, slots, k++);
      dbg::cmp(stream, [=] __device__(int r, int c) { return DEC[((size_t)BC * 64 + r) * 512 + c]; }, b.dec, 512, R / 64, 512, slots, k++);
      dbg::cmp(stream, [=] __device__(int r, int c) { return b2f(VT[((size_t)((BC * 4 + (c >> 8)) * 64 + (r >> 6)) * 256 + (c & 255)) * 64 + (r & 63)]); }, b.big + nv::OV, 7184, R, 1024, slots, k++);
      hipLaunchKernelGGL(dbg::silu_k, dim3((R * 1024 + 255) / 256), dim3(256), 0, stream, b.big, b.o, R);
      dbg::cmp(stream, [=] __device__(int r, int c) { return b2f(A2[(row0 + r) * 2048 + c]); }, b.o, 1024, R, 1024, slots, k++);
      dbg::cmp(stream, [=] __device__(int r, int c) { return b2f(PIN[(row0 + r) * 512 + c]); }, b.big + nv::OP, 7184, R, 512, slots, k++);
      dbg::cmp(stream, [=] __device__(int r, int c) { return b2f(XQ[(row0 + r) * 512 + c]) * (1.f / mk::XSCALE); }, b.big + nv::OX, 7184, R, 512, slots, k++); }
    PH(5);
    hipLaunchKernelGGL(nv::gla_scan, dim3(32), dim3(256), 0, stream, b.big, b.kt, b.dec, b.o, R);
    hipLaunchKernelGGL(nv::gla_out, dim3(R), dim3(256), 0, stream, b.o, b.big, F(10), b.ga);
    hipLaunchKernelGGL(nv::pool_mix, dim3((R * 512 + 255) / 256), dim3(256), 0, stream, b.big, b.mixed, R);
    hipLaunchKernelGGL(nv::pool_lin, dim3((R * 512 + 255) / 256), dim3(256), 0, stream, b.mixed, F(11), F(12), b.py, R);
    hipLaunchKernelGGL(nv::xattn, dim3(R * 4), dim3(256), 0, stream, b.big, b.kv, b.xa);
    dbg::cmp(stream, [=] __device__(int r, int c) { return b2f(A2[(row0 + r) * 2048 + 1024 + c]); }, b.py, 512, R, 512, slots, k++);
    dbg::cmp(stream, [=] __device__(int r, int c) { return b2f(A2[(row0 + r) * 2048 + 1536 + c]); }, b.xa, 512, R, 512, slots, k++);
    PH(6);
    { const bf16_t* GT = (const bf16_t*)(ws + mk::WS_M);
      hipLaunchKernelGGL(dbg::sigm_k, dim3((R * 3072 + 255) / 256), dim3(256), 0, stream, b.big, b.ya, R);
      dbg::cmp(stream, [=] __device__(int r, int c) { return b2f(GT[(row0 + r) * 3072 + c]); }, b.ya, 3072, R, 3072, slots, k++);
      dbg::cmp(stream, [=] __device__(int r, int c) { return b2f(A2[(row0 + r) * 2048 + c]); }, b.ga, 1024, R, 1024, slots, k++); }
    PH(7);
    nv::gemm(stream, b.ga, 1024, F(15), 1024, b.ya, 1024, R, 1024, 1024);
    nv::gemm(stream, b.py, 512, F(16), 1024, b.yb, 1024, R, 1024, 512);
    nv::gemm(stream, b.xa, 512, F(17), 1024, b.yc, 1024, R, 1024, 512);
    hipLaunchKernelGGL(nv::merge, dim3((R * 1024 + 255) / 256), dim3(256), 0, stream, b.big, b.ya, b.yb, b.yc, b.mg, R);
    dbg::cmp(stream, [=] __device__(int r, int c) { return b2f(HN[(row0 + r) * 1024 + c]); }, b.mg, 1024, R, 1024, slots, k++);
    PH(8);
    nv::gemm(stream, b.mg, 1024, F(18), 1024, b.y, 1024, R, 1024, 1024);
    dbg::cmp(stream, [=] __device__(int r, int c) { return Y[(row0 + r) * 1024 + c]; }, b.y, 1024, R, 1024, slots, k++);
    PH(9);
    hipLaunchKernelGGL(nv::resid_norm, dim3(R), dim3(256), 0, stream, b.xo, b.y, F(19), 1.0f, b.xo);
    dbg::cmp(stream, [=] __device__(int r, int c) { return out[(row0 + r) * 1024 + c]; }, b.xo, 1024, R, 1024, slots, k++);
    hipLaunchKernelGGL(nv::rmsnorm, dim3(R), dim3(256), 0, stream, b.xo, 1024, F(20), b.h, 1024, 1024);
    dbg::cmp(stream, [=] __device__(int r, int c) { return b2f(HN[(row0 + r) * 1024 + c]); }, b.h, 1024, R, 1024, slots, k++);
    PH(10);
    nv::gemm(stream, b.h, 1024, F(21), 5632, b.big, 5632, R, 5632, 1024);
    hipLaunchKernelGGL(nv::swiglu, dim3((R * 2816 + 255) / 256), dim3(256), 0, stream, b.big, b.gg, R, 2816);
    dbg::cmp(stream, [=] __device__(int r, int c) { return b2f(Gb[(row0 + r) * 2816 + c]); }, b.gg, 2816, R, 2816, slots, k++);
    PH(11);
    nv::gemm(stream, b.gg, 2816, F(22), 1024, b.y, 1024, R, 1024, 2816);
    dbg::cmp(stream, [=] __device__(int r, int c) { return Y[(row0 + r) * 1024 + c]; }, b.y, 1024, R, 1024, slots, k++);
    PH(12);
    hipLaunchKernelGGL(dbg::report, dim3(1), dim3(64), 0, stream, slots, k, 2e-3f, out);
#endif
}
```

Before: 2.024 ms.

## Quantize gate logs to u8, overlap gate GEMM with mixers, fold log2e into weights

The gate GEMM epilogue now stores 8-bit fixed-point log2(1+exp) values in a tiled per-unit layout instead of bf16 sigmoid gates, and the merge epilogue rebuilds gate ratios with exp2 of differences. This cuts gate traffic and removes divisions. Part of the gate GEMM is moved into phase 5 on half the workgroups so it overlaps the mixers, and log2e/ln2 scales are folded into the transposed weights so exp2 can be used directly in the SwiGLU and forget-gate paths. The memkv tile K-chunk is widened, and extra barriers are added around the k-hooks. Risks are precision loss from u8 gate quantization and added sync cost.

```diff
diff --git a/kernel.hip b/kernel.hip
--- a/kernel.hip
+++ b/kernel.hip
@@ -31,6 +31,19 @@
     __device__ __forceinline__ void done(const Unit&) const {}
 };
 
+
+struct OffsetOrder {
+    int nM, nN, nwg, G, c, base, limit;
+    __host__ __device__ void init(int M, int N, int G_, int c_, int base_, int limit_) { nM = M / BM; nN = N / BM; nwg = nM * nN; G = G_; c = c_; base = base_; limit = limit_ < nwg ? limit_ : nwg; }
+    __host__ __device__ bool next(int i, Unit& u) const {
+        const long L = (long)base + (long)i * G + c; if (L >= limit) return false;
+        int wgid = (int)L; { const int q = nwg / NXCD, r = nwg % NXCD, xcd = wgid % NXCD, off = wgid / NXCD; wgid = (xcd < r ? xcd * (q + 1) : r * (q + 1) + (xcd - r) * q) + off; }
+        const int nig = WGM * nN, gid = wgid / nig, fm = gid * WGM, gsz = (nM - fm) < WGM ? (nM - fm) : WGM;
+        u.pm = fm + ((wgid % nig) % gsz); u.pn = (wgid % nig) / gsz; return true;
+    }
+    __device__ __forceinline__ void a_ready(const Unit&) const {}
+    __device__ __forceinline__ void done(const Unit&) const {}
+};
 
 template <class Epi, class Sched, bool ALIGN_EPI = false, bool SP2 = false>
 __device__ __forceinline__ void gemm_phase(PG8_LAS unsigned char* lds, const Gemm g, const Sched& S, const Epi& E) {
@@ -89,7 +102,11 @@
         const char* nA = has_next ? (const char*)g.A + (size_t)nxt.pm * tstep : cA; const char* nB = has_next ? (const char*)g.Bt + (size_t)nxt.pn * tstep : cB;
         for (int t = 0; t < nt; t += 2) {
             const bool last = (t == nt - 2);
-            if constexpr (Epi::KHOOK) { if (Epi::is_hook(t)) E.khook(acc, cur, t, wr, wc, fr, fq); }
+            if constexpr (Epi::KHOOK) { if (Epi::is_hook(t)) {
+                if constexpr (ALIGN_EPI) { if (wr == 0) PG8_BAR; }
+                E.khook(acc, cur, t, wr, wc, fr, fq);
+                if constexpr (ALIGN_EPI) { if (wr == 1) PG8_BAR; } } }
+
             const char* a1 = cA + (size_t)(t + 1) * kstep;
             const char* a2 = last ? nA : cA + (size_t)(t + 2) * kstep; const char* b2 = last ? nB : cB + (size_t)(t + 2) * kstep;
             const char* a3 = a2 + kstep; const char* b3 = b2 + kstep;
@@ -183,7 +200,8 @@
 constexpr size_t WS_M = 142 * MiB;
 constexpr size_t WS_Q = WS_M, WS_KT = WS_M + 32 * MiB, WS_VT = WS_M + 64 * MiB, WS_PIN = WS_M + 128 * MiB, WS_XQ = WS_M + 160 * MiB;
 constexpr size_t WS_A2 = 334 * MiB;
-constexpr size_t WS_END = 462 * MiB;
+constexpr size_t WS_GC = 462 * MiB;
+constexpr size_t WS_END = 494 * MiB;
 static_assert(WS_W1A + (size_t)5632 * 1024 * 2 <= WS_W1B && WS_W1B + (size_t)1024 * 2816 * 2 <= WS_W2A && WS_W2A + (size_t)5632 * 1024 * 2 <= WS_W2B &&
               WS_W2B + (size_t)1024 * 2816 * 2 <= WS_WIN && WS_WIN + (size_t)7168 * 1024 * 2 <= WS_WUP && WS_WUP + (size_t)1024 * 2048 * 2 <= WS_WO && WS_WPOOL + 131072 <= WS_HN, "ws map");
 
@@ -191,6 +209,7 @@
 constexpr int LDSCTL_OFF = 131072;
 constexpr int CW_BAR = 4096;
 constexpr int NTHREADS = 512;
+constexpr int P5_GATE_UNITS = 4;
 
 __device__ __forceinline__ unsigned cvt_pk_bf16(float lo, float hi) { unsigned r; asm volatile("s_nop 0\n\tv_cvt_pk_bf16_f32 %0, %1, %2" : "=v"(r) : "v"(lo), "v"(hi)); return r; }
 typedef __bf16 bf16x2_t __attribute__((ext_vector_type(2)));
@@ -246,36 +265,41 @@
             for (int m = 0; m < 4; ++m) {
                 const f32x4 a0 = acc[ai][0][m][0], a1 = acc[ai][0][m][1], b0 = acc[ai][1][m][0], b1 = acc[ai][1][m][1];
                 u32x4 w;
-                w.x = cvt_pk_bf16(silu(a0[0]) * b0[0], silu(a0[1]) * b0[1]); w.y = cvt_pk_bf16(silu(a0[2]) * b0[2], silu(a0[3]) * b0[3]);
-                w.z = cvt_pk_bf16(silu(a1[0]) * b1[0], silu(a1[1]) * b1[1]); w.w = cvt_pk_bf16(silu(a1[2]) * b1[2], silu(a1[3]) * b1[3]);
+                w.x = cvt_pk_bf16(a0[0] * b0[0] * rcp(1.f + ex2(a0[0])), a0[1] * b0[1] * rcp(1.f + ex2(a0[1]))); w.y = cvt_pk_bf16(a0[2] * b0[2] * rcp(1.f + ex2(a0[2])), a0[3] * b0[3] * rcp(1.f + ex2(a0[3])));
+                w.z = cvt_pk_bf16(a1[0] * b1[0] * rcp(1.f + ex2(a1[0])), a1[1] * b1[1] * rcp(1.f + ex2(a1[1]))); w.w = cvt_pk_bf16(a1[2] * b1[2] * rcp(1.f + ex2(a1[2])), a1[3] * b1[3] * rcp(1.f + ex2(a1[3])));
                 *(u32x4*)(G + (size_t)(row0 + ai * 128 + m * 16) * FF + col0) = w;
             }
     }
 };
 struct EpiGates {
     static constexpr bool PERM = true, AFTER_DRAIN = false, KHOOK = false; static constexpr int KH0 = -1, KH1 = -1;
-    bf16_t* GT;
+    unsigned char *GA, *GC;
     __device__ __forceinline__ void operator()(Acc& acc, const Unit& u, int wr, int wc, int fr, int fq) const {
-        const int row0 = u.pm * 256 + wr * 64 + fr, col0 = u.pn * 256 + wc * 32 + 8 * fq;
+        const int gsel = u.pn >> 2;
+        unsigned char* gb = (gsel < 2 ? GA + (size_t)gsel * (32u << 20) : GC) + (size_t)(u.pm * 4 + (u.pn & 3)) * 65536u + threadIdx.x * 16u;
 #pragma unroll
         for (int ai = 0; ai < 2; ++ai)
 #pragma unroll
-            for (int m = 0; m < 4; ++m)
+            for (int m = 0; m < 4; ++m) {
+                u32x4 w = {0u, 0u, 0u, 0u};
 #pragma unroll
                 for (int bj = 0; bj < 2; ++bj) {
                     const f32x4 a0 = acc[ai][bj][m][0], a1 = acc[ai][bj][m][1];
-                    float v[8];
-#pragma unroll
-                    for (int j = 0; j < 4; ++j) { v[j] = fmaxf(sigm(a0[j]), 1e-20f); v[4 + j] = fmaxf(sigm(a1[j]), 1e-20f); }
-                    u32x4 w; w.x = cvt_pk_bf16(v[0], v[1]); w.y = cvt_pk_bf16(v[2], v[3]); w.z = cvt_pk_bf16(v[4], v[5]); w.w = cvt_pk_bf16(v[6], v[7]);
-                    *(u32x4*)(GT + (size_t)(row0 + ai * 128 + m * 16) * 3072 + col0 + bj * 128) = w;
+                    unsigned w0 = 0u, w1 = 0u;
+#pragma unroll
+                    for (int j = 0; j < 4; ++j) {
+                        w0 = __builtin_amdgcn_cvt_pk_u8_f32(rintf(32.f * __log2f(1.f + ex2(a0[j]))), j, w0);
+                        w1 = __builtin_amdgcn_cvt_pk_u8_f32(rintf(32.f * __log2f(1.f + ex2(a1[j]))), j, w1); }
+                    if (bj == 0) { w.x = w0; w.y = w1; } else { w.z = w0; w.w = w1; }
                 }
+                *(u32x4*)(gb + (unsigned)((ai * 4 + m) * 8192)) = w;
+            }
     }
 };
 struct EpiMerge {
     static constexpr bool PERM = true, AFTER_DRAIN = false, KHOOK = true; static constexpr int KH0 = 16, KH1 = 24;
     static __device__ __forceinline__ bool is_hook(int t) { return t == 4 || t == 8 || t == 12 || t == 16 || t == 24; }
-    const bf16_t* GT; bf16_t* MG; const float* RR;
+    const unsigned char *GA, *GC; bf16_t* MG; const float* RR;
     __device__ __forceinline__ void khook(Acc& acc, const Unit& u, int t, int wr, int wc, int fr, int fq) const {
         int ofr = fr, ofq = fq; asm volatile("" : "+v"(ofr), "+v"(ofq));
         {
@@ -297,39 +321,52 @@
             }
             if (t < 16) return;
         }
-        const unsigned off0 = ((unsigned)(u.pm * 256 + wr * 64 + ofr) * 3072u + (unsigned)(u.pn * 256 + wc * 32 + 8 * ofq) + (t == 16 ? 0u : 1024u)) * 2u;
-        const char* gb = (const char*)GT;
-#pragma unroll
-        for (int ai = 0; ai < 2; ++ai)
-#pragma unroll
-            for (int m = 0; m < 4; ++m)
+        int otid = threadIdx.x; asm volatile("" : "+v"(otid));
+        const size_t uo = (size_t)(u.pm * 4 + u.pn) * 65536u + (unsigned)otid * 16u;
+        const unsigned char* gb = GA + (t == 16 ? (size_t)0 : (size_t)(32u << 20)) + uo;
+        const unsigned char* gn = t == 16 ? GA + (size_t)(32u << 20) + uo : GC + uo;
+#pragma unroll
+        for (int ai = 0; ai < 2; ++ai) {
+            u32x4 qpv[4], qnv[4];
+#pragma unroll
+            for (int m = 0; m < 4; ++m) { const unsigned o = (unsigned)((ai * 4 + m) * 8192); qpv[m] = *(const u32x4*)(gb + o); qnv[m] = *(const u32x4*)(gn + o); }
+#pragma unroll
+            for (int m = 0; m < 4; ++m) {
+                const u32x4 qp4 = qpv[m], qn4 = qnv[m];
 #pragma unroll
                 for (int bj = 0; bj < 2; ++bj) {
-                    const unsigned o = off0 + (unsigned)((ai * 128 + m * 16) * 3072 + bj * 128) * 2u;
-                    const u32x4 nu = *(const u32x4*)(gb + o), de = *(const u32x4*)(gb + o + 2048u);
+                    const u32x2 qp = bj == 0 ? (u32x2){qp4.x, qp4.y} : (u32x2){qp4.z, qp4.w}, qn = bj == 0 ? (u32x2){qn4.x, qn4.y} : (u32x2){qn4.z, qn4.w};
                     f32x4& a0 = acc[ai][bj][m][0]; f32x4& a1 = acc[ai][bj][m][1];
-                    a0[0] *= bflo(nu.x) * rcp(bflo(de.x)); a0[1] *= bfhi(nu.x) * rcp(bfhi(de.x)); a0[2] *= bflo(nu.y) * rcp(bflo(de.y)); a0[3] *= bfhi(nu.y) * rcp(bfhi(de.y));
-                    a1[0] *= bflo(nu.z) * rcp(bflo(de.z)); a1[1] *= bfhi(nu.z) * rcp(bfhi(de.z)); a1[2] *= bflo(nu.w) * rcp(bflo(de.w)); a1[3] *= bfhi(nu.w) * rcp(bfhi(de.w));
-                    asm volatile("" ::: "memory"); }
+                    a0[0] *= ex2(((float)((qn.x) & 255u) - (float)((qp.x) & 255u)) * 0.03125f);             a0[1] *= ex2(((float)((qn.x >> 8) & 255u) - (float)((qp.x >> 8) & 255u)) * 0.03125f);
+                    a0[2] *= ex2(((float)((qn.x >> 16) & 255u) - (float)((qp.x >> 16) & 255u)) * 0.03125f); a0[3] *= ex2(((float)(qn.x >> 24) - (float)(qp.x >> 24)) * 0.03125f);
+                    a1[0] *= ex2(((float)((qn.y) & 255u) - (float)((qp.y) & 255u)) * 0.03125f);             a1[1] *= ex2(((float)((qn.y >> 8) & 255u) - (float)((qp.y >> 8) & 255u)) * 0.03125f);
+                    a1[2] *= ex2(((float)((qn.y >> 16) & 255u) - (float)((qp.y >> 16) & 255u)) * 0.03125f); a1[3] *= ex2(((float)(qn.y >> 24) - (float)(qp.y >> 24)) * 0.03125f); } }
+            asm volatile("" ::: "memory"); }
     }
     __device__ __forceinline__ void operator()(Acc& acc, const Unit& u, int wr, int wc, int fr, int fq) const {
         int ofr = fr, ofq = fq; asm volatile("" : "+v"(ofr), "+v"(ofq));
         const unsigned r0 = (unsigned)(u.pm * 256 + wr * 64 + ofr), c0 = (unsigned)(u.pn * 256 + wc * 32 + 8 * ofq);
-        const char* gb = (const char*)GT; char* mb = (char*)MG;
-#pragma unroll
-        for (int ai = 0; ai < 2; ++ai)
-#pragma unroll
-            for (int m = 0; m < 4; ++m)
+        const unsigned char* gb = GC + (size_t)(u.pm * 4 + u.pn) * 65536u + threadIdx.x * 16u; char* mb = (char*)MG;
+#pragma unroll
+        for (int ai = 0; ai < 2; ++ai) {
+            u32x4 qcv[4];
+#pragma unroll
+            for (int m = 0; m < 4; ++m) qcv[m] = *(const u32x4*)(gb + (unsigned)((ai * 4 + m) * 8192));
+#pragma unroll
+            for (int m = 0; m < 4; ++m) {
+                const u32x4 qc4 = qcv[m];
 #pragma unroll
                 for (int bj = 0; bj < 2; ++bj) {
                     const unsigned r = r0 + (unsigned)(ai * 128 + m * 16), cc = c0 + (unsigned)(bj * 128);
-                    const u32x4 gc = *(const u32x4*)(gb + (r * 3072u + 2048u + cc) * 2u);
+                    const u32x2 qc = bj == 0 ? (u32x2){qc4.x, qc4.y} : (u32x2){qc4.z, qc4.w};
                     const f32x4 a0 = acc[ai][bj][m][0], a1 = acc[ai][bj][m][1];
                     u32x4 w;
-                    w.x = cvt_pk_bf16(a0[0] * bflo(gc.x), a0[1] * bfhi(gc.x)); w.y = cvt_pk_bf16(a0[2] * bflo(gc.y), a0[3] * bfhi(gc.y));
-                    w.z = cvt_pk_bf16(a1[0] * bflo(gc.z), a1[1] * bfhi(gc.z)); w.w = cvt_pk_bf16(a1[2] * bflo(gc.w), a1[3] * bfhi(gc.w));
+                    w.x = cvt_pk_bf16(a0[0] * ex2((float)(qc.x & 255u) * -0.03125f), a0[1] * ex2((float)((qc.x >> 8) & 255u) * -0.03125f));
+                    w.y = cvt_pk_bf16(a0[2] * ex2((float)((qc.x >> 16) & 255u) * -0.03125f), a0[3] * ex2((float)(qc.x >> 24) * -0.03125f));
+                    w.z = cvt_pk_bf16(a1[0] * ex2((float)(qc.y & 255u) * -0.03125f), a1[1] * ex2((float)((qc.y >> 8) & 255u) * -0.03125f));
+                    w.w = cvt_pk_bf16(a1[2] * ex2((float)((qc.y >> 16) & 255u) * -0.03125f), a1[3] * ex2((float)(qc.y >> 24) * -0.03125f));
                     *(u32x4*)(mb + (r * 1024u + cc) * 2u) = w;
-                    asm volatile("" ::: "memory"); }
+                    asm volatile("" ::: "memory"); } } }
     }
 };
 struct EpiInProj {
@@ -386,28 +423,28 @@
                     const int cw = h * 128 + wc * 32 + 8 * (fr >> 2) + 4 * n + (fr & 3);
                     const bf16x8 wf = (fq < 2) ? ld16(WFU + (size_t)cw * 16 + 8 * fq) : zero8;
                     const int kk = wc * 32 + 8 * fq + 4 * n;
-                    const f32x4 bias = *(const f32x4*)(b_f + h * 128 + kk);
+                    const f32x4 bias = *(const f32x4*)(b_f + h * 128 + kk) * LOG2E;
                     f32x4 la[4];
 #pragma unroll
                     for (int m = 0; m < 4; ++m) { f32x4 f = mfma16(wf, ff[m], (f32x4){0.f, 0.f, 0.f, 0.f});
 #pragma unroll
-                        for (int j = 0; j < 4; ++j) { const float x = f[j] + bias[j]; const float e = ex2(-fabsf(x) * LOG2E);
-                            la[m][j] = (fminf(x, 0.f) - __log2f(1.f + e) * LN2) * (1.f / 16.f); } }
+                        for (int j = 0; j < 4; ++j) { const float x = f[j] + bias[j]; const float e = ex2(-fabsf(x));
+                            la[m][j] = (fminf(x, 0.f) - __log2f(1.f + e)) * (1.f / 16.f); } }
                     f32x4 run = (f32x4){0.f, 0.f, 0.f, 0.f};
 #pragma unroll
                     for (int m = 0; m < 4; ++m)
 #pragma unroll
                         for (int j = 0; j < 4; ++j) { float x = la[m][j];
                             x += row_shr<1>(x); x += row_shr<2>(x); x += row_shr<4>(x); x += row_shr<8>(x);
-                            const float tot = __shfl(x, lane | 15);
+                            const float tot = __int_as_float(__builtin_amdgcn_update_dpp(0, __float_as_int(x), 0x15F, 0xf, 0xf, false));
                             la[m][j] = x + run[j]; run[j] += tot; }
 #pragma unroll
                     for (int m = 0; m < 4; ++m) { const int s = 16 * m + fr; const f32x4 a = acc[ai][bj][m][n];
-                        const unsigned w0 = cvt_pk_bf16(a[0] * ex2((run[0] - la[m][0]) * LOG2E), a[1] * ex2((run[1] - la[m][1]) * LOG2E));
-                        const unsigned w1 = cvt_pk_bf16(a[2] * ex2((run[2] - la[m][2]) * LOG2E), a[3] * ex2((run[3] - la[m][3]) * LOG2E));
+                        const unsigned w0 = cvt_pk_bf16(a[0] * ex2(run[0] - la[m][0]), a[1] * ex2(run[1] - la[m][1]));
+                        const unsigned w1 = cvt_pk_bf16(a[2] * ex2(run[2] - la[m][2]), a[3] * ex2(run[3] - la[m][3]));
                         ktb[(kk + 0) * 64 + s] = (bf16_t)(w0 & 0xffffu); ktb[(kk + 1) * 64 + s] = (bf16_t)(w0 >> 16);
                         ktb[(kk + 2) * 64 + s] = (bf16_t)(w1 & 0xffffu); ktb[(kk + 3) * 64 + s] = (bf16_t)(w1 >> 16); }
-                    if (fr == 0) *(f32x4*)(DEC + (size_t)(b * 64 + c) * 512 + h * 128 + kk) = (f32x4){ex2(run[0] * LOG2E), ex2(run[1] * LOG2E), ex2(run[2] * LOG2E), ex2(run[3] * LOG2E)};
+                    if (fr == 0) *(f32x4*)(DEC + (size_t)(b * 64 + c) * 512 + h * 128 + kk) = (f32x4){ex2(run[0]), ex2(run[1]), ex2(run[2]), ex2(run[3])};
                 }
             }
         }
@@ -458,7 +495,7 @@
 }
 
 __device__ __forceinline__ unsigned pk2(float lo, float hi) { return cvt_pk_bf16(lo, hi); }
-__device__ __forceinline__ void transpose_item(const float* W, int ldw, int k0, int ns0, bf16_t* WT, int ldt, int dr0, int dk0, LAS float* scr, int lane) {
+__device__ __forceinline__ void transpose_item(const float* W, int ldw, int k0, int ns0, bf16_t* WT, int ldt, int dr0, int dk0, LAS float* scr, int lane, float wscale = 1.f) {
     f32x4 v[8];
 #pragma unroll
     for (int i = 0; i < 8; ++i) { const int kk = (lane >> 3) + 8 * i; v[i] = *(const f32x4*)(W + (size_t)(k0 + kk) * ldw + ns0 + 4 * (lane & 7)); }
@@ -468,7 +505,7 @@
     const int c = lane & 7;
 #pragma unroll
     for (int j = 0; j < 4; ++j) { const int n = (lane >> 3) + 8 * j; const LAS float* s = scr + (8 * c) * 33 + n;
-        u32x4 o; o.x = pk2(s[0 * 33], s[1 * 33]); o.y = pk2(s[2 * 33], s[3 * 33]); o.z = pk2(s[4 * 33], s[5 * 33]); o.w = pk2(s[6 * 33], s[7 * 33]);
+        u32x4 o; o.x = pk2(s[0 * 33] * wscale, s[1 * 33] * wscale); o.y = pk2(s[2 * 33] * wscale, s[3 * 33] * wscale); o.z = pk2(s[4 * 33] * wscale, s[5 * 33] * wscale); o.w = pk2(s[6 * 33] * wscale, s[7 * 33] * wscale);
         *(u32x4*)(WT + (size_t)(dr0 + n) * ldt + dk0 + 8 * c) = o; }
     asm volatile("s_waitcnt lgkmcnt(0)" ::: "memory");
 }
@@ -489,7 +526,7 @@
 #pragma unroll
         for (int f = 0; f < 2; ++f) {
             if (r >= 0 && r < I_FA) { const int kb = r / 176, nb = r % 176, c = 32 * nb; const int dr = c < FF ? 256 * (c / 128) + (c % 128) : 256 * ((c - FF) / 128) + 128 + ((c - FF) % 128);
-                transpose_item(P.in[f ? I_F2WI : I_F1WI], 2 * FF, 64 * kb, c, (bf16_t*)(ws + (f ? WS_W2A : WS_W1A)), 1024, dr, 64 * kb, scr, lane); r = -1; }
+                transpose_item(P.in[f ? I_F2WI : I_F1WI], 2 * FF, 64 * kb, c, (bf16_t*)(ws + (f ? WS_W2A : WS_W1A)), 1024, dr, 64 * kb, scr, lane, c < FF ? -LOG2E : -LN2); r = -1; }
             if (r >= 0) r -= I_FA;
             if (r >= 0 && r < I_FB) { const int kb = r / 32, nb = r % 32;
                 transpose_item(P.in[f ? I_F2WO : I_F1WO], 1024, 64 * kb, 32 * nb, (bf16_t*)(ws + (f ? WS_W2B : WS_W1B)), FF, 32 * nb, 64 * kb, scr, lane); r = -1; }
@@ -497,7 +534,7 @@
         }
         if (r < 0) continue;
         if (r < I_IN) { const int kb = r / 224, nb = r % 224, dr = 32 * nb, sc = dr < 3072 ? dr : dr + 16;
-            transpose_item(P.in[I_WIN], 7184, 64 * kb, sc, (bf16_t*)(ws + WS_WIN), 1024, dr, 64 * kb, scr, lane); continue; } r -= I_IN;
+            transpose_item(P.in[I_WIN], 7184, 64 * kb, sc, (bf16_t*)(ws + WS_WIN), 1024, dr, 64 * kb, scr, lane, dr >= 4096 ? -LOG2E : 1.f); continue; } r -= I_IN;
         if (r < I_UG) { const int kb = r / 32, nb = r % 32; transpose_item(P.in[I_WUPG], 1024, 64 * kb, 32 * nb, (bf16_t*)(ws + WS_WUP), 2048, 32 * nb, 64 * kb, scr, lane); continue; } r -= I_UG;
         if (r < I_UP) { const int kb = r / 32, nb = r % 32; transpose_item(P.in[I_WUPP], 1024, 64 * kb, 32 * nb, (bf16_t*)(ws + WS_WUP), 2048, 32 * nb, 1024 + 64 * kb, scr, lane); continue; } r -= I_UP;
         if (r < I_UP) { const int kb = r / 32, nb = r % 32; transpose_item(P.in[I_WUPX], 1024, 64 * kb, 32 * nb, (bf16_t*)(ws + WS_WUP), 2048, 32 * nb, 1536 + 64 * kb, scr, lane); continue; } r -= I_UP;
@@ -509,7 +546,7 @@
     { const int gt = blockIdx.x * NTHREADS + threadIdx.x, NT = gridDim.x * NTHREADS;
       bf16_t* WF = (bf16_t*)(ws + WS_WF); bf16_t* WFU = (bf16_t*)(ws + WS_WFU);
       for (int i = gt; i < 16384; i += NT) { const int n = i >> 10, k = i & 1023; WF[i] = (bf16_t)(cvt_pk_bf16(P.in[I_WIN][(size_t)k * 7184 + 3072 + n], 0.f) & 0xffffu); }
-      for (int i = gt; i < 8192; i += NT) { const int c = i >> 4, r = i & 15; WFU[i] = (bf16_t)(cvt_pk_bf16(P.in[I_WFU][r * 512 + c], 0.f) & 0xffffu); } }
+      for (int i = gt; i < 8192; i += NT) { const int c = i >> 4, r = i & 15; WFU[i] = (bf16_t)(cvt_pk_bf16(P.in[I_WFU][r * 512 + c] * LOG2E, 0.f) & 0xffffu); } }
     bf16_t* HN = (bf16_t*)(ws + WS_HN); bf16_t* MEMN = (bf16_t*)(ws + WS_MEMN);
     for (int m = gw; m < T + 2048; m += NGW) {
         if (m < T) { const Row x = ld_row_nt(P.in[I_X] + (size_t)m * 1024, lane); st_row_bf(mul_g(x, rs_of(row_ss(x)), ld_row(P.in[I_F1G], lane)), HN + (size_t)m * 1024, lane, (LAS unsigned char*)nullptr); }
@@ -517,7 +554,7 @@
     }
 }
 
-constexpr int MKV_PITCH = 144, MKV_A = 64 * MKV_PITCH, MKV_STAGE = 192 * MKV_PITCH;
+constexpr int MKV_KC = 128, MKV_NCH = 1024 / MKV_KC, MKV_PITCH = MKV_KC * 2 + 16, MKV_A = 64 * MKV_PITCH, MKV_STAGE = 192 * MKV_PITCH, MKV_NP = 192 * (MKV_KC / 8) / 512;
 __device__ __forceinline__ void memkv_tile(const Ptrs& P, LAS unsigned char* lds, int wave, int lane) {
     unsigned char* ws = P.ws;
     const bf16_t* MEMN = (const bf16_t*)(ws + WS_MEMN); const bf16_t* W = (const bf16_t*)(ws + WS_WMKV);
@@ -525,31 +562,31 @@
     const int li = lane & 31, hh = lane >> 5, tid = threadIdx.x;
     for (int tile = blockIdx.x; tile < 256; tile += gridDim.x) {
         const int tm = tile >> 3, tn = tile & 7, m0 = 64 * tm + 32 * (wave & 1), n0 = 128 * tn + 32 * (wave >> 1);
-        const bf16_t* src[3]; unsigned dst[3];
-#pragma unroll
-        for (int j = 0; j < 3; ++j) { const int p = tid + 512 * j, row = p >> 3, c16 = p & 7;
+        const bf16_t* src[MKV_NP]; unsigned dst[MKV_NP];
+#pragma unroll
+        for (int j = 0; j < MKV_NP; ++j) { const int p = tid + 512 * j, row = p / (MKV_KC / 8), c16 = p % (MKV_KC / 8);
             src[j] = (row < 64 ? MEMN + (size_t)(64 * tm + row) * 1024 : W + (size_t)(128 * tn + row - 64) * 1024) + 8 * c16;
             dst[j] = (unsigned)(row * MKV_PITCH + 16 * c16); }
-        u32x4 r[3];
-#pragma unroll
-        for (int j = 0; j < 3; ++j) r[j] = *(const u32x4*)(src[j]);
-#pragma unroll
-        for (int j = 0; j < 3; ++j) *(LAS u32x4*)(lds + dst[j]) = r[j];
+        u32x4 r[MKV_NP];
+#pragma unroll
+        for (int j = 0; j < MKV_NP; ++j) r[j] = *(const u32x4*)(src[j]);
+#pragma unroll
+        for (int j = 0; j < MKV_NP; ++j) *(LAS u32x4*)(lds + dst[j]) = r[j];
         __syncthreads();
         f32x16 acc; for (int i = 0; i < 16; ++i) acc[i] = 0.f;
         const unsigned ao = (unsigned)((32 * (wave & 1) + li) * MKV_PITCH + 16 * hh), wo = (unsigned)(MKV_A + (32 * (wave >> 1) + li) * MKV_PITCH + 16 * hh);
 #pragma unroll 1
-        for (int kc = 0; kc < 16; ++kc) {
+        for (int kc = 0; kc < MKV_NCH; ++kc) {
             LAS unsigned char* cur = lds + (kc & 1) * MKV_STAGE; LAS unsigned char* nxt = lds + ((kc + 1) & 1) * MKV_STAGE;
-            if (kc + 1 < 16) {
-#pragma unroll
-                for (int j = 0; j < 3; ++j) r[j] = *(const u32x4*)(src[j] + 64 * (kc + 1)); }
-#pragma unroll
-            for (int st = 0; st < 4; ++st) { const bf16x8 af = *(const LAS bf16x8*)(cur + ao + 32 * st), wf = *(const LAS bf16x8*)(cur + wo + 32 * st);
+            if (kc + 1 < MKV_NCH) {
+#pragma unroll
+                for (int j = 0; j < MKV_NP; ++j) r[j] = *(const u32x4*)(src[j] + MKV_KC * (kc + 1)); }
+#pragma unroll
+            for (int st = 0; st < MKV_KC / 16; ++st) { const bf16x8 af = *(const LAS bf16x8*)(cur + ao + 32 * st), wf = *(const LAS bf16x8*)(cur + wo + 32 * st);
                 acc = tn < 4 ? mfma32(wf, af, acc) : mfma32(af, wf, acc); }
-            if (kc + 1 < 16) {
-#pragma unroll
-                for (int j = 0; j < 3; ++j) *(LAS u32x4*)(nxt + dst[j]) = r[j]; }
+            if (kc + 1 < MKV_NCH) {
+#pragma unroll
+                for (int j = 0; j < MKV_NP; ++j) *(LAS u32x4*)(nxt + dst[j]) = r[j]; }
             __syncthreads();
         }
         if (tn < 4) {
@@ -1030,15 +1067,22 @@
                     (const bf16_t*)(ws + WS_FLOW), (const bf16_t*)(ws + WS_WFU), P.in[I_BF]};
         pg8::gemm_phase<EpiInProj, pg8::StaticOrder, true, true>(lds, g, S, E); } } }
     SEAM(4);
-    if (IN(5)) p5_mixers(P, lds, wave, lane);
+    unsigned char* GA = (unsigned char*)P.out + ((size_t)64 << 20); unsigned char* GC = (unsigned char*)(ws + WS_GC);
+    const int gate_early = (G == 256) ? 128 * P5_GATE_UNITS : 0;
+    if (IN(5)) { p5_mixers(P, lds, wave, lane);
+        if (G == 256 && ((c >> 3) & 1)) { __syncthreads();
+            pg8::Gemm g{HN, (const bf16_t*)(ws + WS_WIN) + (size_t)4096 * 1024, T, 3072, D}; pg8::OffsetOrder S; S.init(T, 3072, 128, ((c >> 4) << 3) | (c & 7), 0, gate_early); EpiGates E{GA, GC};
+            pg8::gemm_phase<EpiGates, pg8::OffsetOrder, true, true>(lds, g, S, E); } }
     SEAM(5);
-    if (IN(7)) { { pg8::Gemm g{HN, (const bf16_t*)(ws + WS_WIN) + (size_t)4096 * 1024, T, 3072, D}; pg8::StaticOrder S; S.init(T, 3072, G, c); EpiGates E{(bf16_t*)(ws + WS_M)};
-        pg8::gemm_phase<EpiGates, pg8::StaticOrder, true, true>(lds, g, S, E); }
+    if (IN(7)) { { pg8::Gemm g{HN, (const bf16_t*)(ws + WS_WIN) + (size_t)4096 * 1024, T, 3072, D}; pg8::OffsetOrder S; S.init(T, 3072, G, c, gate_early, 1 << 30); EpiGates E{GA, GC};
+        pg8::gemm_phase<EpiGates, pg8::OffsetOrder, true, true>(lds, g, S, E); }
         gla_rfac_rows(P); }
+    if constexpr (DBL_PHASE == 7) { if (IN(7)) { xcd_barrier(bar); { pg8::Gemm g{HN, (const bf16_t*)(ws + WS_WIN) + (size_t)4096 * 1024, T, 3072, D}; pg8::StaticOrder S; S.init(T, 3072, G, c); EpiGates E{GA, GC};
+        pg8::gemm_phase<EpiGates, pg8::StaticOrder, true, true>(lds, g, S, E); } } }
     SEAM(7);
-    if (IN(8)) { pg8::Gemm g{A2, (const bf16_t*)(ws + WS_WUP), T, D, 2048}; pg8::StaticOrder S; S.init(T, D, G, c); EpiMerge E{(const bf16_t*)(ws + WS_M), HN, (const float*)(ws + WS_DEC)};
+    if (IN(8)) { pg8::Gemm g{A2, (const bf16_t*)(ws + WS_WUP), T, D, 2048}; pg8::StaticOrder S; S.init(T, D, G, c); EpiMerge E{GA, GC, HN, (const float*)(ws + WS_DEC)};
         pg8::gemm_phase<EpiMerge, pg8::StaticOrder, true, true>(lds, g, S, E); }
-    if constexpr (DBL_PHASE == 8) { if (IN(8)) { xcd_barrier(bar); { pg8::Gemm g{A2, (const bf16_t*)(ws + WS_WUP), T, D, 2048}; pg8::StaticOrder S; S.init(T, D, G, c); EpiMerge E{(const bf16_t*)(ws + WS_M), HN, (const float*)(ws + WS_DEC)};
+    if constexpr (DBL_PHASE == 8) { if (IN(8)) { xcd_barrier(bar); { pg8::Gemm g{A2, (const bf16_t*)(ws + WS_WUP), T, D, 2048}; pg8::StaticOrder S; S.init(T, D, G, c); EpiMerge E{GA, GC, HN, (const float*)(ws + WS_DEC)};
         pg8::gemm_phase<EpiMerge, pg8::StaticOrder, true, true>(lds, g, S, E); } } }
     SEAM(8);
     if (IN(9)) { pg8::Gemm g{HN, (const bf16_t*)(ws + WS_WO), T, D, D}; pg8::StaticOrder S; S.init(T, D, G, c); EpiYbf E{(bf16_t*)Y};
```

Measured after the change: 1.941 ms (median of 2 runs). -4.1%, faster.
